# Optimization experiments

Hardware: AMD Instinct MI355X
Metric: run time of the kernel (lower is better)

## Reference

```python
"""One inference step of a hybrid diffusion / flow-matching backbone (2 trunk layers).

Layer 0 (even): parallel head groups of
  A = grouped-query attention (8 q heads / 2 kv heads, head_dim 64, per-head RMS-normed q/k,
      2-D axial rotary over the latent grid, swept in 128-query blocks) and
  B = bidirectional multi-scale retention (8 heads, dk = dv = 64, chunkwise-recurrent, one scan per
      direction with its own learned decays, GroupNorm + swish gate),
  sharing one combined input projection and one output projection.
Layer 1 (odd): parallel head groups of
  C = differential attention (4 heads, two 64-d q/k maps per head, 128-d values, learned lambda, subln) and
  D = windowed grouped-query attention (8 q / 2 kv heads, |i-j| <= 128, learned per-head sink logit, banded blocks).
Every layer: adaLN-modulated pre-RMSNorm, residual adds, then a PEER channel mixer
(16384 single-neuron experts, 8 product-key heads, top-16). One final RMSNorm.
Context tokens form an un-noised prefix: modulated by c_ctx, they read only context tokens;
latent tokens read all context tokens plus latent tokens.

Inputs:
  x_prompt (BATCH, SEQ, D_MODEL)         context tokens of group (i)
  x_sample (DEC_BATCH, DEC_SEQ, D_MODEL) latent tokens of group (ii)
  c (DEC_BATCH, D_MODEL), c_ctx (D_MODEL,)
  cache_a_k, cache_a_v  (DEC_BATCH, N_EVEN, A_KV_HEADS, PAST_LEN, HEAD_DIM)
  state_ret_fwd, state_ret_bwd (DEC_BATCH, N_EVEN, B_HEADS, B_DK, B_DV)
  cache_c_k (DEC_BATCH, N_ODD, 2*C_HEADS, PAST_LEN, HEAD_DIM), cache_c_v (DEC_BATCH, N_ODD, C_HEADS, PAST_LEN, C_VDIM)
  cache_d_k, cache_d_v  (DEC_BATCH, N_ODD, D_KV_HEADS, PAST_LEN, HEAD_DIM)
  followed by the weights.
Output tuple:
  (y_prompt (BATCH, SEQ, D_MODEL), y_sample (DEC_BATCH, DEC_SEQ, D_MODEL),
   new_a_k, new_a_v (BATCH, N_EVEN, A_KV_HEADS, SEQ, HEAD_DIM),
   new_ret_fwd, new_ret_bwd (BATCH, N_EVEN, B_HEADS, B_DK, B_DV),
   new_c_k (BATCH, N_ODD, 2*C_HEADS, SEQ, HEAD_DIM), new_c_v (BATCH, N_ODD, C_HEADS, SEQ, C_VDIM),
   new_d_k, new_d_v (BATCH, N_ODD, D_KV_HEADS, SEQ, HEAD_DIM))
"""
import math
import jax, jax.numpy as jnp
from jax import lax
import numpy as np

D_MODEL = 1024
BATCH = 16
SEQ = 256
DEPTH = 2
DEC_BATCH = 4
DEC_SEQ = 1024
PAST_LEN = 256

GRID_W = 64
HEAD_DIM = 64
N_EVEN = (DEPTH + 1) // 2
N_ODD = DEPTH // 2
A_HEADS = 8
A_KV_HEADS = 2
A_GROUP = A_HEADS // A_KV_HEADS
B_HEADS = 8
B_DK = 64
B_DV = 64
C_HEADS = 4
C_VDIM = 2 * HEAD_DIM
D_HEADS = 8
D_KV_HEADS = 2
D_GROUP = D_HEADS // D_KV_HEADS
WINDOW = 128
Q_BLOCK = 128
RET_CHUNK = 128
ROPE_BASE = 10000.0
ROPE_PAIRS = HEAD_DIM // 4
EVEN_WIDTHS = (A_HEADS * HEAD_DIM, A_KV_HEADS * HEAD_DIM, A_KV_HEADS * HEAD_DIM,
               B_HEADS * B_DK, B_HEADS * B_DK, B_HEADS * B_DV, B_HEADS * B_DV)
EVEN_IN = A_HEADS * HEAD_DIM + 2 * A_KV_HEADS * HEAD_DIM + 2 * B_HEADS * B_DK + 2 * B_HEADS * B_DV
ODD_WIDTHS = (C_HEADS * 2 * HEAD_DIM, C_HEADS * 2 * HEAD_DIM, C_HEADS * C_VDIM,
              D_HEADS * HEAD_DIM, D_KV_HEADS * HEAD_DIM, D_KV_HEADS * HEAD_DIM)
ODD_IN = 4 * C_HEADS * HEAD_DIM + C_HEADS * C_VDIM + D_HEADS * HEAD_DIM + 2 * D_KV_HEADS * HEAD_DIM
MIX_WIDTH = A_HEADS * HEAD_DIM + B_HEADS * B_DV
PEER_HEADS = 8
PEER_NKEYS = 128
PEER_N = PEER_NKEYS * PEER_NKEYS
PEER_TOPK = 16
PEER_QDIM = 256
PEER_HALF = PEER_QDIM // 2
PEER_BLOCK = 128
EPS = 1e-6
NEG_INF = -1e30
F32 = jnp.float32


def rmsnorm(x, g):
    xf = x.astype(F32)
    y = xf * lax.rsqrt(jnp.mean(xf * xf, axis=-1, keepdims=True) + EPS)
    return (y * g.astype(F32)).astype(x.dtype)


def head_norm(x):
    xf = x.astype(F32)
    mu = jnp.mean(xf, axis=-1, keepdims=True)
    var = jnp.mean(jnp.square(xf - mu), axis=-1, keepdims=True)
    return (xf - mu) * lax.rsqrt(var + EPS)


def ada(x, gain, shift, scale):
    return rmsnorm(x, gain) * (1.0 + scale[:, None, :]) + shift[:, None, :]


def split_cols(t, widths):
    points, acc = [], 0
    for w in widths[:-1]:
        acc += w
        points.append(acc)
    return jnp.split(t, points, axis=-1)


def to_heads(t, n_heads):
    bsz, L, _ = t.shape
    return t.reshape(bsz, L, n_heads, -1).transpose(0, 2, 1, 3)


def axial_rope_tables(n_tokens):
    rows = n_tokens // GRID_W
    row = jnp.repeat(jnp.arange(rows, dtype=F32), GRID_W)
    col = jnp.tile(jnp.arange(GRID_W, dtype=F32), rows)
    inv = ROPE_BASE ** (-jnp.arange(ROPE_PAIRS, dtype=F32) / ROPE_PAIRS)
    ang = jnp.concatenate([row[:, None] * inv, col[:, None] * inv], axis=-1)
    return jnp.cos(ang), jnp.sin(ang)


def apply_rope(x, cos, sin):
    half = x.shape[-1] // 2
    x1 = x[..., :half].astype(F32)
    x2 = x[..., half:].astype(F32)
    return jnp.concatenate([x1 * cos - x2 * sin, x1 * sin + x2 * cos], axis=-1).astype(x.dtype)


def block_attn(q, k, v, sink=None):
    bsz, hkv, grp, lq, d = q.shape
    nb = lq // Q_BLOCK
    scale = d ** -0.5
    qs = jnp.moveaxis(q.reshape(bsz, hkv, grp, nb, Q_BLOCK, d), 3, 0)

    def one_block(qb):
        s = jnp.einsum('bhgqd,bhkd->bhgqk', qb, k).astype(F32) * scale
        if sink is not None:
            s0 = jnp.broadcast_to(sink.astype(F32)[None, :, :, None, None], (bsz, hkv, grp, Q_BLOCK, 1))
            s = jnp.concatenate([s0, s], axis=-1)
        p = jax.nn.softmax(s, axis=-1)
        if sink is not None:
            p = p[..., 1:]
        return jnp.einsum('bhgqk,bhkd->bhgqd', p.astype(v.dtype), v)

    o = lax.map(one_block, qs)
    return jnp.moveaxis(o, 0, 3).reshape(bsz, hkv, grp, lq, d)


def diff_attn(q, k, v, lam):
    bsz, h, _, lq, d = q.shape
    nb = lq // Q_BLOCK
    qs = jnp.moveaxis(q.reshape(bsz, h, 2, nb, Q_BLOCK, d), 3, 0)

    def one_block(qb):
        s = jnp.einsum('bhcqd,bhckd->bhcqk', qb, k).astype(F32) * (d ** -0.5)
        p = jax.nn.softmax(s, axis=-1)
        a = p[:, :, 0] - lam * p[:, :, 1]
        return jnp.einsum('bhqk,bhkv->bhqv', a.astype(v.dtype), v)

    o = lax.map(one_block, qs)
    return jnp.moveaxis(o, 0, 2).reshape(bsz, h, lq, v.shape[-1])


def window_attn(q, k, v, k_ctx, v_ctx, sink):
    bsz, hkv, grp, L, d = q.shape
    nb = L // Q_BLOCK
    lc = k_ctx.shape[2]
    scale = d ** -0.5
    qb = q.reshape(bsz, hkv, grp, nb, Q_BLOCK, d)

    def band(t):
        tp = jnp.pad(t, ((0, 0), (0, 0), (Q_BLOCK, Q_BLOCK), (0, 0))).reshape(bsz, hkv, nb + 2, Q_BLOCK, d)
        return jnp.concatenate([tp[:, :, :-2], tp[:, :, 1:-1], tp[:, :, 2:]], axis=3)

    kb, vb = band(k), band(v)
    qi = jnp.arange(Q_BLOCK)
    kj = jnp.arange(3 * Q_BLOCK)
    rel = qi[:, None] + Q_BLOCK - kj[None, :]
    key_pos = jnp.arange(nb)[:, None] * Q_BLOCK - Q_BLOCK + kj[None, :]
    mask = (jnp.abs(rel) <= WINDOW)[None] & ((key_pos >= 0) & (key_pos < L))[:, None, :]
    s_band = jnp.where(mask, jnp.einsum('bhgnqd,bhnkd->bhgnqk', qb, kb).astype(F32) * scale, NEG_INF)
    s_ctx = jnp.einsum('bhgnqd,bhcd->bhgnqc', qb, k_ctx).astype(F32) * scale
    s_sink = jnp.broadcast_to(sink.astype(F32)[None, :, :, None, None, None], (bsz, hkv, grp, nb, Q_BLOCK, 1))
    p = jax.nn.softmax(jnp.concatenate([s_sink, s_ctx, s_band], axis=-1), axis=-1)
    o = (jnp.einsum('bhgnqc,bhcd->bhgnqd', p[..., 1:1 + lc].astype(v.dtype), v_ctx)
         + jnp.einsum('bhgnqk,bhnkd->bhgnqd', p[..., 1 + lc:].astype(v.dtype), vb))
    return o.reshape(bsz, hkv, grp, L, d)


def retention(q, k, v, log_gamma, s0, inclusive):
    bsz, h, L, _ = q.shape
    dv = v.shape[-1]
    n = L // RET_CHUNK
    idx = jnp.arange(RET_CHUNK, dtype=F32)
    diff = idx[:, None] - idx[None, :]
    keep = (diff >= 0) if inclusive else (diff > 0)
    intra = jnp.where(keep, jnp.exp(jnp.where(keep, diff, 0.0) * log_gamma[:, None, None]), 0.0)
    q_dec = jnp.exp((idx + 1.0) * log_gamma[:, None])
    k_dec = jnp.exp((RET_CHUNK - 1.0 - idx) * log_gamma[:, None])
    c_dec = jnp.exp(RET_CHUNK * log_gamma)

    def chunks(t):
        return jnp.moveaxis(t.astype(F32).reshape(bsz, h, n, RET_CHUNK, t.shape[-1]), 2, 0)

    def step(s, blk):
        qc, kc, vc = blk
        o = (jnp.einsum('bhqk,bhkv->bhqv', jnp.einsum('bhqd,bhkd->bhqk', qc, kc) * intra, vc)
             + jnp.einsum('bhqd,bhdv->bhqv', qc * q_dec[..., None], s))
        s = s * c_dec[:, None, None] + jnp.einsum('bhkd,bhkv->bhdv', kc * k_dec[..., None], vc)
        return s, o

    s, o = lax.scan(step, s0.astype(F32), (chunks(q), chunks(k), chunks(v)))
    return jnp.moveaxis(o, 0, 2).reshape(bsz, h, L, dv), s


def even_mixer(h, w_in, w_out, q_gain, k_gain, decay_fwd, decay_bwd, cache):
    bsz, L, _ = h.shape
    aq, ak, av, rq, rk, rv, rg = split_cols(h @ w_in, EVEN_WIDTHS)
    aq = rmsnorm(aq.reshape(bsz, L, A_KV_HEADS, A_GROUP, HEAD_DIM), q_gain).transpose(0, 2, 3, 1, 4)
    ak = rmsnorm(ak.reshape(bsz, L, A_KV_HEADS, HEAD_DIM), k_gain).transpose(0, 2, 1, 3)
    av = av.reshape(bsz, L, A_KV_HEADS, HEAD_DIM).transpose(0, 2, 1, 3)
    rq = to_heads(rq, B_HEADS)
    rk = to_heads(rk, B_HEADS) * (B_DK ** -0.5)
    rv = to_heads(rv, B_HEADS)
    lg_f = jax.nn.log_sigmoid(decay_fwd.astype(F32))
    lg_b = jax.nn.log_sigmoid(decay_bwd.astype(F32))
    if cache is None:
        a_out = block_attn(aq, ak, av)
        s0_f = jnp.zeros((bsz, B_HEADS, B_DK, B_DV), F32)
        s0_b = jnp.zeros((bsz, B_HEADS, B_DK, B_DV), F32)
    else:
        ck, cv, s0_f, s0_b = cache
        cos, sin = axial_rope_tables(L)
        a_out = block_attn(apply_rope(aq, cos, sin),
                           jnp.concatenate([ck, apply_rope(ak, cos, sin)], axis=2),
                           jnp.concatenate([cv, av], axis=2))
    o_f, s_f = retention(rq, rk, rv, lg_f, s0_f, True)
    o_b, s_b = retention(rq[:, :, ::-1], rk[:, :, ::-1], rv[:, :, ::-1], lg_b, s0_b, False)
    r = head_norm(o_f + o_b[:, :, ::-1]).astype(h.dtype)
    r = r.transpose(0, 2, 1, 3).reshape(bsz, L, B_HEADS * B_DV) * jax.nn.silu(rg)
    a_out = a_out.transpose(0, 3, 1, 2, 4).reshape(bsz, L, A_HEADS * HEAD_DIM)
    out = jnp.concatenate([a_out, r], axis=-1) @ w_out
    if cache is None:
        return out, (ak, av, s_f.astype(h.dtype), s_b.astype(h.dtype))
    return out, None


def odd_mixer(h, w_in, w_out, lq1, lk1, lq2, lk2, subln, sink, lam_init, cache):
    bsz, L, _ = h.shape
    cq, ck, cv, dq, dk, dv = split_cols(h @ w_in, ODD_WIDTHS)
    cq = cq.reshape(bsz, L, C_HEADS, 2, HEAD_DIM).transpose(0, 2, 3, 1, 4)
    ck = ck.reshape(bsz, L, C_HEADS, 2, HEAD_DIM).transpose(0, 2, 3, 1, 4)
    cv = cv.reshape(bsz, L, C_HEADS, C_VDIM).transpose(0, 2, 1, 3)
    dq = dq.reshape(bsz, L, D_KV_HEADS, D_GROUP, HEAD_DIM).transpose(0, 2, 3, 1, 4)
    dk = dk.reshape(bsz, L, D_KV_HEADS, HEAD_DIM).transpose(0, 2, 1, 3)
    dv = dv.reshape(bsz, L, D_KV_HEADS, HEAD_DIM).transpose(0, 2, 1, 3)
    lam = (jnp.exp(jnp.sum(lq1.astype(F32) * lk1.astype(F32)))
           - jnp.exp(jnp.sum(lq2.astype(F32) * lk2.astype(F32))) + lam_init)
    sink = sink.reshape(D_KV_HEADS, D_GROUP)
    if cache is None:
        c_out = diff_attn(cq, ck, cv, lam)
        d_out = block_attn(dq, dk, dv, sink)
        new_ctx = (ck.reshape(bsz, 2 * C_HEADS, L, HEAD_DIM), cv, dk, dv)
    else:
        cache_ck, cache_cv, cache_dk, cache_dv = cache
        lc = cache_ck.shape[2]
        cos, sin = axial_rope_tables(L)
        c_out = diff_attn(apply_rope(cq, cos, sin),
                          jnp.concatenate([cache_ck.reshape(bsz, C_HEADS, 2, lc, HEAD_DIM), apply_rope(ck, cos, sin)], axis=3),
                          jnp.concatenate([cache_cv, cv], axis=2), lam)
        d_out = window_attn(apply_rope(dq, cos, sin), apply_rope(dk, cos, sin), dv, cache_dk, cache_dv, sink)
        new_ctx = None
    c_out = rmsnorm(c_out, subln) * (1.0 - lam_init)
    c_out = c_out.transpose(0, 2, 1, 3).reshape(bsz, L, C_HEADS * C_VDIM)
    d_out = d_out.transpose(0, 3, 1, 2, 4).reshape(bsz, L, D_HEADS * HEAD_DIM)
    out = jnp.concatenate([c_out, d_out], axis=-1) @ w_out
    return out, new_ctx


def peer(h, w_q, sub_keys, u, v):
    bsz, L, dm = h.shape
    t = bsz * L
    x = h.reshape(t, dm)
    q = (x @ w_q).reshape(t, PEER_HEADS, 2, PEER_HALF)
    s = jnp.einsum('thcd,hcnd->thcn', q, sub_keys).astype(F32)
    s1, i1 = lax.top_k(s[:, :, 0], PEER_TOPK)
    s2, i2 = lax.top_k(s[:, :, 1], PEER_TOPK)
    cand = (s1[..., :, None] + s2[..., None, :]).reshape(t, PEER_HEADS, PEER_TOPK * PEER_TOPK)
    cidx = (i1[..., :, None] * PEER_NKEYS + i2[..., None, :]).reshape(t, PEER_HEADS, PEER_TOPK * PEER_TOPK)
    top_s, pos = lax.top_k(cand, PEER_TOPK)
    idx = jnp.take_along_axis(cidx, pos, axis=-1)
    g = jax.nn.softmax(top_s, axis=-1)
    nblk = t // PEER_BLOCK

    def one_block(blk):
        xb, ib, gb = blk
        a = jnp.einsum('td,thkd->thk', xb, u[ib])
        w = (gb * jax.nn.gelu(a.astype(F32))).astype(v.dtype)
        return jnp.einsum('thk,thkd->td', w, v[ib])

    out = lax.map(one_block, (x.reshape(nblk, PEER_BLOCK, dm),
                              idx.reshape(nblk, PEER_BLOCK, PEER_HEADS, PEER_TOPK),
                              g.reshape(nblk, PEER_BLOCK, PEER_HEADS, PEER_TOPK)))
    return out.reshape(bsz, L, dm)


def setup_inputs(seed: int = 0) -> dict:
    key = jax.random.key(seed)
    ks = iter(jax.random.split(key, 48))

    def nrm(shape, s):
        return s * jax.random.normal(next(ks), shape, F32)

    gam = 1.0 - 2.0 ** (-5.0 - np.arange(B_HEADS, dtype=np.float32))
    decay_logit = jnp.asarray(np.log(gam / (1.0 - gam)), dtype=F32)
    return {
        'x_prompt': nrm((BATCH, SEQ, D_MODEL), 1.0),
        'x_sample': nrm((DEC_BATCH, DEC_SEQ, D_MODEL), 1.0),
        'c': nrm((DEC_BATCH, D_MODEL), 1.0),
        'c_ctx': nrm((D_MODEL,), 1.0),
        'cache_a_k': nrm((DEC_BATCH, N_EVEN, A_KV_HEADS, PAST_LEN, HEAD_DIM), 1.0),
        'cache_a_v': nrm((DEC_BATCH, N_EVEN, A_KV_HEADS, PAST_LEN, HEAD_DIM), 1.0),
        'state_ret_fwd': nrm((DEC_BATCH, N_EVEN, B_HEADS, B_DK, B_DV), 0.5),
        'state_ret_bwd': nrm((DEC_BATCH, N_EVEN, B_HEADS, B_DK, B_DV), 0.5),
        'cache_c_k': nrm((DEC_BATCH, N_ODD, 2 * C_HEADS, PAST_LEN, HEAD_DIM), 1.0),
        'cache_c_v': nrm((DEC_BATCH, N_ODD, C_HEADS, PAST_LEN, C_VDIM), 1.0),
        'cache_d_k': nrm((DEC_BATCH, N_ODD, D_KV_HEADS, PAST_LEN, HEAD_DIM), 1.0),
        'cache_d_v': nrm((DEC_BATCH, N_ODD, D_KV_HEADS, PAST_LEN, HEAD_DIM), 1.0),
        'mod_w': nrm((DEPTH, D_MODEL, 6 * D_MODEL), 0.5 * D_MODEL ** -0.5),
        'mod_b': nrm((DEPTH, 6 * D_MODEL), 0.01),
        'norm_mix': 1.0 + nrm((DEPTH, D_MODEL), 0.05),
        'norm_ffn': 1.0 + nrm((DEPTH, D_MODEL), 0.05),
        'norm_final': 1.0 + nrm((D_MODEL,), 0.05),
        'ev_w_in': nrm((N_EVEN, D_MODEL, EVEN_IN), D_MODEL ** -0.5),
        'ev_w_out': nrm((N_EVEN, MIX_WIDTH, D_MODEL), MIX_WIDTH ** -0.5),
        'a_q_norm': 1.0 + nrm((N_EVEN, HEAD_DIM), 0.05),
        'a_k_norm': 1.0 + nrm((N_EVEN, HEAD_DIM), 0.05),
        'ret_decay_fwd': decay_logit + nrm((N_EVEN, B_HEADS), 0.05),
        'ret_decay_bwd': decay_logit + nrm((N_EVEN, B_HEADS), 0.05),
        'od_w_in': nrm((N_ODD, D_MODEL, ODD_IN), D_MODEL ** -0.5),
        'od_w_out': nrm((N_ODD, MIX_WIDTH, D_MODEL), MIX_WIDTH ** -0.5),
        'c_lambda_q1': nrm((N_ODD, HEAD_DIM), 0.1),
        'c_lambda_k1': nrm((N_ODD, HEAD_DIM), 0.1),
        'c_lambda_q2': nrm((N_ODD, HEAD_DIM), 0.1),
        'c_lambda_k2': nrm((N_ODD, HEAD_DIM), 0.1),
        'c_subln': 1.0 + nrm((N_ODD, C_VDIM), 0.05),
        'd_sink': nrm((N_ODD, D_HEADS), 0.5),
        'peer_w_q': nrm((DEPTH, D_MODEL, PEER_HEADS * PEER_QDIM), D_MODEL ** -0.5),
        'peer_subkeys': nrm((DEPTH, PEER_HEADS, 2, PEER_NKEYS, PEER_HALF), PEER_HALF ** -0.5),
        'peer_u': nrm((DEPTH, PEER_N, D_MODEL), D_MODEL ** -0.5),
        'peer_v': nrm((DEPTH, PEER_N, D_MODEL), 0.25),
    }


def reference(x_prompt, x_sample, c, c_ctx,
              cache_a_k, cache_a_v, state_ret_fwd, state_ret_bwd,
              cache_c_k, cache_c_v, cache_d_k, cache_d_v,
              mod_w, mod_b, norm_mix, norm_ffn, norm_final,
              ev_w_in, ev_w_out, a_q_norm, a_k_norm, ret_decay_fwd, ret_decay_bwd,
              od_w_in, od_w_out, c_lambda_q1, c_lambda_k1, c_lambda_q2, c_lambda_k2, c_subln, d_sink,
              peer_w_q, peer_subkeys, peer_u, peer_v):
    xp, xs = x_prompt, x_sample
    new_ak, new_av, new_sf, new_sb = [], [], [], []
    new_ck, new_cv, new_dk, new_dv = [], [], [], []
    for layer in range(DEPTH):
        e = layer // 2
        mod_p = jnp.split(jax.nn.silu(c_ctx)[None, :] @ mod_w[layer] + mod_b[layer], 6, axis=-1)
        mod_s = jnp.split(jax.nn.silu(c) @ mod_w[layer] + mod_b[layer], 6, axis=-1)
        hp = ada(xp, norm_mix[layer], mod_p[0], mod_p[1])
        hs = ada(xs, norm_mix[layer], mod_s[0], mod_s[1])
        if layer % 2 == 0:
            out_p, ctx = even_mixer(hp, ev_w_in[e], ev_w_out[e], a_q_norm[e], a_k_norm[e],
                                    ret_decay_fwd[e], ret_decay_bwd[e], None)
            new_ak.append(ctx[0]); new_av.append(ctx[1]); new_sf.append(ctx[2]); new_sb.append(ctx[3])
            out_s, _ = even_mixer(hs, ev_w_in[e], ev_w_out[e], a_q_norm[e], a_k_norm[e],
                                  ret_decay_fwd[e], ret_decay_bwd[e],
                                  (cache_a_k[:, e], cache_a_v[:, e], state_ret_fwd[:, e], state_ret_bwd[:, e]))
        else:
            lam_init = 0.8 - 0.6 * math.exp(-0.3 * layer)
            out_p, ctx = odd_mixer(hp, od_w_in[e], od_w_out[e], c_lambda_q1[e], c_lambda_k1[e],
                                   c_lambda_q2[e], c_lambda_k2[e], c_subln[e], d_sink[e], lam_init, None)
            new_ck.append(ctx[0]); new_cv.append(ctx[1]); new_dk.append(ctx[2]); new_dv.append(ctx[3])
            out_s, _ = odd_mixer(hs, od_w_in[e], od_w_out[e], c_lambda_q1[e], c_lambda_k1[e],
                                 c_lambda_q2[e], c_lambda_k2[e], c_subln[e], d_sink[e], lam_init,
                                 (cache_c_k[:, e], cache_c_v[:, e], cache_d_k[:, e], cache_d_v[:, e]))
        xp = xp + mod_p[2][:, None, :] * out_p
        xs = xs + mod_s[2][:, None, :] * out_s
        xp = xp + mod_p[5][:, None, :] * peer(ada(xp, norm_ffn[layer], mod_p[3], mod_p[4]),
                                              peer_w_q[layer], peer_subkeys[layer], peer_u[layer], peer_v[layer])
        xs = xs + mod_s[5][:, None, :] * peer(ada(xs, norm_ffn[layer], mod_s[3], mod_s[4]),
                                              peer_w_q[layer], peer_subkeys[layer], peer_u[layer], peer_v[layer])
    y_prompt = rmsnorm(xp, norm_final)
    y_sample = rmsnorm(xs, norm_final)
    new_a_k = jnp.stack(new_ak, axis=1)
    new_a_v = jnp.stack(new_av, axis=1)
    new_ret_fwd = jnp.stack(new_sf, axis=1)
    new_ret_bwd = jnp.stack(new_sb, axis=1)
    new_c_k = jnp.stack(new_ck, axis=1)
    new_c_v = jnp.stack(new_cv, axis=1)
    new_d_k = jnp.stack(new_dk, axis=1)
    new_d_v = jnp.stack(new_dv, axis=1)
    return (y_prompt, y_sample, new_a_k, new_a_v, new_ret_fwd, new_ret_bwd, new_c_k, new_c_v, new_d_k, new_d_v)
```

## Files before the change

### kernel.hip

```cpp
#include <hip/hip_runtime.h>
#include <hip/hip_cooperative_groups.h>
#include <cstdio>
namespace cg = cooperative_groups;

#ifndef MULTI_LAUNCH
#define MULTI_LAUNCH 0
#endif

typedef unsigned short u16;
typedef __attribute__((ext_vector_type(8))) short bf16x8;
typedef __attribute__((ext_vector_type(16))) float f32x16;
typedef __attribute__((ext_vector_type(4))) unsigned u32x4;

#define DEV __device__ __forceinline__

constexpr size_t OUT_AK = 8388608, OUT_AV = 8912896, OUT_RF = 9437184, OUT_RB = 9961472,
                 OUT_CK = 10485760, OUT_CV = 12582912, OUT_DK = 14680064, OUT_DV = 15204352;
constexpr float LAM_INIT = 0.35550906f;

struct Params {
  const float *xp, *xs, *c, *cctx, *cak, *cav, *srf, *srb, *cck, *ccv, *cdk, *cdv;
  const float *mod_w, *mod_b, *norm_mix, *norm_ffn, *norm_final;
  const float *ev_w_in, *ev_w_out, *a_q_norm, *a_k_norm, *rdf, *rdb;
  const float *od_w_in, *od_w_out, *lq1, *lk1, *lq2, *lk2, *subln, *dsink;
  const float *peer_wq, *peer_sk, *peer_u, *peer_v;
  float* out;
  float *MOD, *ROPEC, *ROPES, *X, *SC;
  u16 *WT_EVIN, *WT_EVOUT, *WT_ODIN, *WT_ODOUT, *WT_PQ, *SUBK, *U16, *V16, *H, *MIX, *Q1, *Q2, *SG;
  u16 *KA, *VA, *RK, *RV, *KC, *VC, *KD, *VD, *PQ;
  unsigned* BAR;
  unsigned char *U8, *V8; float *SU, *SV;
};

DEV u16 f2bf(float f) { unsigned u = __float_as_uint(f); u += 0x7fffu + ((u >> 16) & 1u); return (u16)(u >> 16); }
DEV float bf2f(unsigned b) { return __uint_as_float(b << 16); }
DEV unsigned pack2(float a, float b) { return (unsigned)f2bf(a) | ((unsigned)f2bf(b) << 16); }
DEV float bflo(unsigned w) { return __uint_as_float(w << 16); }
DEV float bfhi(unsigned w) { return __uint_as_float(w & 0xffff0000u); }
DEV float silu_f(float v) { return v / (1.f + __expf(-v)); }
DEV float gelu_tanh(float a) {
  float z = 0.7978845608f * (a + 0.044715f * a * a * a);
  float e = __expf(2.f * z);
  float th = 1.f - 2.f / (e + 1.f);
  return 0.5f * a * (1.f + th);
}
template <int CTRL> DEV float dpp_f(float v) {
  return __int_as_float(__builtin_amdgcn_update_dpp(0, __float_as_int(v), CTRL, 0xF, 0xF, true));
}
template <int CTRL> DEV unsigned dpp_u(unsigned v) {
  return (unsigned)__builtin_amdgcn_update_dpp(0, (int)v, CTRL, 0xF, 0xF, true);
}
DEV float row_sum16(float v) {
  v += dpp_f<0xB1>(v); v += dpp_f<0x4E>(v); v += dpp_f<0x141>(v); v += dpp_f<0x140>(v); return v;
}
DEV float row_max16(float v) {
  v = fmaxf(v, dpp_f<0xB1>(v)); v = fmaxf(v, dpp_f<0x4E>(v)); v = fmaxf(v, dpp_f<0x141>(v)); v = fmaxf(v, dpp_f<0x140>(v)); return v;
}
DEV float rlane(float v, int l) { return __int_as_float(__builtin_amdgcn_readlane(__float_as_int(v), l)); }
DEV float wave_sum(float v) {
  v = row_sum16(v);
  return (rlane(v, 0) + rlane(v, 16)) + (rlane(v, 32) + rlane(v, 48));
}
DEV unsigned wave_max_u(unsigned v) {
  v = max(v, dpp_u<0xB1>(v)); v = max(v, dpp_u<0x4E>(v)); v = max(v, dpp_u<0x141>(v)); v = max(v, dpp_u<0x140>(v));
  unsigned a = (unsigned)__builtin_amdgcn_readlane((int)v, 0), b = (unsigned)__builtin_amdgcn_readlane((int)v, 16);
  unsigned c = (unsigned)__builtin_amdgcn_readlane((int)v, 32), d = (unsigned)__builtin_amdgcn_readlane((int)v, 48);
  return max(max(a, b), max(c, d));
}
DEV float half_sum32(float v) { v = row_sum16(v); return v + __shfl_xor(v, 16); }
DEV unsigned fkey(float f) { unsigned u = __float_as_uint(f); return (u & 0x80000000u) ? ~u : (u | 0x80000000u); }
DEV f32x16 mfma32(bf16x8 a, bf16x8 b, f32x16 c) { return __builtin_amdgcn_mfma_f32_32x32x16_bf16(a, b, c, 0, 0, 0); }
DEV void zero16(f32x16& v) {
#pragma unroll
  for (int i = 0; i < 16; i++) v[i] = 0.f;
}
DEV size_t kvoff(bool smp, int b, int hh, int tpos, int H, int DW, int LS, int off) {
  return smp ? (size_t)4096 * H * DW + ((size_t)(b * H + hh) * LS + off + tpos) * DW
             : ((size_t)(b * H + hh) * 256 + tpos) * DW;
}


DEV float wave_max_f(float v) {
  v = row_max16(v);
  return fmaxf(fmaxf(rlane(v, 0), rlane(v, 16)), fmaxf(rlane(v, 32), rlane(v, 48)));
}
DEV int wave_sum_i(int v) {
  v += (int)dpp_u<0xB1>((unsigned)v); v += (int)dpp_u<0x4E>((unsigned)v); v += (int)dpp_u<0x141>((unsigned)v); v += (int)dpp_u<0x140>((unsigned)v);
  return (__builtin_amdgcn_readlane(v, 0) + __builtin_amdgcn_readlane(v, 16)) + (__builtin_amdgcn_readlane(v, 32) + __builtin_amdgcn_readlane(v, 48));
}
DEV int mbcnt64(unsigned long long m) { return (int)__builtin_amdgcn_mbcnt_hi((unsigned)(m >> 32), __builtin_amdgcn_mbcnt_lo((unsigned)m, 0u)); }
template <bool SGN> DEV void prep_quant(const float* __restrict__ src, unsigned char* __restrict__ dst, float* __restrict__ scale, int row0) {
  int lane = threadIdx.x & 63, wave = threadIdx.x >> 6;
  for (int rr = wave; rr < 16; rr += 4) {
    int row = row0 + rr;
    const float* x = src + (size_t)row * 1024;
    float4 v[4]; float mx = 0.f;
#pragma unroll
    for (int i = 0; i < 4; i++) {
      v[i] = *(const float4*)(x + (i * 64 + lane) * 4);
      mx = fmaxf(mx, fmaxf(fmaxf(fabsf(v[i].x), fabsf(v[i].y)), fmaxf(fabsf(v[i].z), fabsf(v[i].w))));
    }
    mx = wave_max_f(mx);
    float inv = mx > 0.f ? 127.f / mx : 0.f;
    unsigned w[4];
#pragma unroll
    for (int i = 0; i < 4; i++) {
      int off = SGN ? 0 : 128;
      unsigned b0 = (unsigned)((int)rintf(v[i].x * inv) + off) & 255u, b1 = (unsigned)((int)rintf(v[i].y * inv) + off) & 255u;
      unsigned b2 = (unsigned)((int)rintf(v[i].z * inv) + off) & 255u, b3 = (unsigned)((int)rintf(v[i].w * inv) + off) & 255u;
      w[i] = b0 | (b1 << 8) | (b2 << 16) | (b3 << 24);
    }
    *(uint4*)(dst + (size_t)row * 1024 + lane * 16) = make_uint4(w[0], w[1], w[2], w[3]);
    if (lane == 0) scale[row] = mx * (1.f / 127.f);
  }
}

DEV void prep_transpose(const float* __restrict__ W, int N, u16* __restrict__ Wt, int tile, float* sm) {
  int ntn = N >> 6; int kt = tile / ntn, nt = tile % ntn;
  int k0 = kt * 64, n0 = nt * 64; int t = threadIdx.x;
#pragma unroll
  for (int i = 0; i < 4; i++) {
    int k = (t >> 4) + 16 * i; int c4 = (t & 15) * 4;
    float4 v = *(const float4*)(W + (size_t)(k0 + k) * N + n0 + c4);
    sm[k * 65 + c4] = v.x; sm[k * 65 + c4 + 1] = v.y; sm[k * 65 + c4 + 2] = v.z; sm[k * 65 + c4 + 3] = v.w;
  }
  __syncthreads();
  int n = t >> 2, kc = (t & 3) * 16;
  unsigned pk[8];
#pragma unroll
  for (int j = 0; j < 8; j++) pk[j] = pack2(sm[(kc + 2 * j) * 65 + n], sm[(kc + 2 * j + 1) * 65 + n]);
  uint4* dst = (uint4*)(Wt + (size_t)(n0 + n) * 1024 + k0 + kc);
  dst[0] = make_uint4(pk[0], pk[1], pk[2], pk[3]);
  dst[1] = make_uint4(pk[4], pk[5], pk[6], pk[7]);
  __syncthreads();
}
DEV void conv_item(const float* __restrict__ src, u16* __restrict__ dst) {
  int t = threadIdx.x;
#pragma unroll
  for (int i = 0; i < 8; i++) {
    int e = (i * 256 + t) * 8;
    float4 a = *(const float4*)(src + e), b = *(const float4*)(src + e + 4);
    *(uint4*)(dst + e) = make_uint4(pack2(a.x, a.y), pack2(a.z, a.w), pack2(b.x, b.y), pack2(b.z, b.w));
  }
}
DEV void prep_mod(const Params& p, int it, float* sm) {
  int l = it / 96, n0 = (it % 96) * 64; int t = threadIdx.x;
  float* sc = sm;
  for (int i = t; i < 5120; i += 256) {
    int b = i >> 10, k = i & 1023;
    float v = (b == 0) ? p.cctx[k] : p.c[(b - 1) * 1024 + k];
    sc[i] = silu_f(v);
  }
  __syncthreads();
  int col = t & 63, kg = t >> 6;
  float a0 = 0, a1 = 0, a2 = 0, a3 = 0, a4 = 0;
  const float* w = p.mod_w + (size_t)l * 1024 * 6144 + n0 + col;
  for (int k = kg; k < 1024; k += 4) {
    float wv = w[(size_t)k * 6144];
    a0 += sc[k] * wv; a1 += sc[1024 + k] * wv; a2 += sc[2048 + k] * wv; a3 += sc[3072 + k] * wv; a4 += sc[4096 + k] * wv;
  }
  float* red = sm + 5120;
  red[(kg * 5 + 0) * 64 + col] = a0; red[(kg * 5 + 1) * 64 + col] = a1; red[(kg * 5 + 2) * 64 + col] = a2;
  red[(kg * 5 + 3) * 64 + col] = a3; red[(kg * 5 + 4) * 64 + col] = a4;
  __syncthreads();
  if (t < 64) {
#pragma unroll
    for (int b = 0; b < 5; b++) {
      float s = red[(0 * 5 + b) * 64 + t] + red[(1 * 5 + b) * 64 + t] + red[(2 * 5 + b) * 64 + t] + red[(3 * 5 + b) * 64 + t];
      p.MOD[(size_t)(l * 5 + b) * 6144 + n0 + t] = s + p.mod_b[l * 6144 + n0 + t];
    }
  }
  __syncthreads();
}
DEV void prep_cache(const Params& p, int it) {
  const float* src; u16* dst;
  if (it < 8)       { int ch = it;      src = p.cak + (size_t)ch * 16384; dst = p.KA + (size_t)4096 * 2 * 64 + (size_t)ch * 1280 * 64; }
  else if (it < 16) { int ch = it - 8;  src = p.cav + (size_t)ch * 16384; dst = p.VA + (size_t)4096 * 2 * 64 + (size_t)ch * 1280 * 64; }
  else if (it < 48) { int ch = it - 16; src = p.cck + (size_t)ch * 16384; dst = p.KC + (size_t)4096 * 8 * 64 + (size_t)ch * 1280 * 64; }
  else if (it < 80) { int ch = (it - 48) >> 1, hf = (it - 48) & 1;
                      src = p.ccv + (size_t)ch * 32768 + hf * 16384; dst = p.VC + (size_t)4096 * 4 * 128 + (size_t)ch * 1280 * 128 + hf * 16384; }
  else if (it < 88) { int ch = it - 80; src = p.cdk + (size_t)ch * 16384; dst = p.KD + (size_t)4096 * 2 * 64 + (size_t)ch * 1280 * 64; }
  else              { int ch = it - 88; src = p.cdv + (size_t)ch * 16384; dst = p.VD + (size_t)4096 * 2 * 64 + (size_t)ch * 1280 * 64; }
  conv_item(src, dst);
}
DEV void prep_rope(const Params& p, int it) {
  for (int i = 0; i < 16; i++) {
    int idx = it * 4096 + i * 256 + threadIdx.x;
    int tpos = idx >> 5, a = idx & 31;
    float pos = (a < 16) ? (float)(tpos >> 6) : (float)(tpos & 63);
    float inv = exp2f(-(float)(a & 15) * (13.287712379549449f / 16.f));
    float ang = pos * inv;
    p.ROPEC[idx] = __cosf(ang); p.ROPES[idx] = __sinf(ang);
  }
}
constexpr int PREP_T0 = 704, PREP_T1 = PREP_T0 + 256, PREP_T2 = PREP_T1 + 576, PREP_T3 = PREP_T2 + 256, PREP_T4 = PREP_T3 + 1024;
constexpr int PREP_U = PREP_T4 + 2048, PREP_V = PREP_U + 2048, PREP_SK = PREP_V + 32, PREP_CA = PREP_SK + 96, PREP_RO = PREP_CA + 8, PREP_MOD = PREP_RO + 192;
DEV void phase_prep(const Params& p, int bid, int nb, char* smem) {
  float* sm = (float*)smem;
  for (int it0 = bid; it0 < PREP_MOD; it0 += nb) {
    int it = (it0 < 192) ? (PREP_RO + it0) : (it0 - 192);
    if (it < PREP_T0) prep_transpose(p.ev_w_in, 2816, p.WT_EVIN, it, sm);
    else if (it < PREP_T1) prep_transpose(p.ev_w_out, 1024, p.WT_EVOUT, it - PREP_T0, sm);
    else if (it < PREP_T2) prep_transpose(p.od_w_in, 2304, p.WT_ODIN, it - PREP_T1, sm);
    else if (it < PREP_T3) prep_transpose(p.od_w_out, 1024, p.WT_ODOUT, it - PREP_T2, sm);
    else if (it < PREP_T4) { int j = it - PREP_T3; int l = j >> 9; prep_transpose(p.peer_wq + (size_t)l * 1024 * 2048, 2048, p.WT_PQ + (size_t)l * 2048 * 1024, j & 511, sm); }
    else if (it < PREP_U) prep_quant<true>(p.peer_u, p.U8, p.SU, (it - PREP_T4) * 16);
    else if (it < PREP_V) prep_quant<false>(p.peer_v, p.V8, p.SV, (it - PREP_U) * 16);
    else if (it < PREP_SK) { size_t o = (size_t)(it - PREP_V) * 16384; conv_item(p.peer_sk + o, p.SUBK + o); }
    else if (it < PREP_CA) prep_cache(p, it - PREP_SK);
    else if (it < PREP_RO) prep_rope(p, it - PREP_CA);
    else prep_mod(p, it - PREP_RO, sm);
  }
}

DEV void phase_ada(const Params& p, int layer, const float* __restrict__ gain, int shift_i, int scale_i, bool from_input, int bid, int nb) {
  int wave = threadIdx.x >> 6, lane = threadIdx.x & 63;
  for (int T = bid * 4 + wave; T < 8192; T += nb * 4) {
    const float* xr = from_input ? (T < 4096 ? p.xp + (size_t)T * 1024 : p.xs + (size_t)(T - 4096) * 1024) : p.X + (size_t)T * 1024;
    int mb = T < 4096 ? 0 : 1 + ((T - 4096) >> 10);
    const float* md = p.MOD + (size_t)(layer * 5 + mb) * 6144;
    float4 v[4]; float ss = 0;
#pragma unroll
    for (int i = 0; i < 4; i++) { v[i] = *(const float4*)(xr + (i * 64 + lane) * 4); ss += v[i].x * v[i].x + v[i].y * v[i].y + v[i].z * v[i].z + v[i].w * v[i].w; }
    ss = wave_sum(ss);
    float rstd = rsqrtf(ss * (1.f / 1024.f) + 1e-6f);
#pragma unroll
    for (int i = 0; i < 4; i++) {
      int col = (i * 64 + lane) * 4;
      float4 g = *(const float4*)(gain + col), sh = *(const float4*)(md + shift_i * 1024 + col), sc = *(const float4*)(md + scale_i * 1024 + col);
      float y0 = v[i].x * rstd * g.x * (1.f + sc.x) + sh.x, y1 = v[i].y * rstd * g.y * (1.f + sc.y) + sh.y;
      float y2 = v[i].z * rstd * g.z * (1.f + sc.z) + sh.z, y3 = v[i].w * rstd * g.w * (1.f + sc.w) + sh.w;
      *(uint2*)(p.H + (size_t)T * 1024 + col) = make_uint2(pack2(y0, y1), pack2(y2, y3));
    }
  }
}

#define GLOAD8(PA, PB) \
  ra0 = *(const u32x4*)(PA); ra1 = *(const u32x4*)((PA) + sa32); ra2 = *(const u32x4*)((PA) + 2 * sa32); ra3 = *(const u32x4*)((PA) + 3 * sa32); \
  rb0 = *(const u32x4*)(PB); rb1 = *(const u32x4*)((PB) + sb32); rb2 = *(const u32x4*)((PB) + 2 * sb32); rb3 = *(const u32x4*)((PB) + 3 * sb32);
#define GLOAD8N(PA, PB) \
  na0 = *(const u32x4*)(PA); na1 = *(const u32x4*)((PA) + sa32); na2 = *(const u32x4*)((PA) + 2 * sa32); na3 = *(const u32x4*)((PA) + 3 * sa32); \
  nb0 = *(const u32x4*)(PB); nb1 = *(const u32x4*)((PB) + sb32); nb2 = *(const u32x4*)((PB) + 2 * sb32); nb3 = *(const u32x4*)((PB) + 3 * sb32);
#define GSTORE8(BUF) { u16* wa_ = (u16*)(smem + (BUF) * 36864) + lrow * 72 + lkc; u16* wb_ = wa_ + 128 * 72; \
  *(u32x4*)(wa_) = ra0; *(u32x4*)(wa_ + 32 * 72) = ra1; *(u32x4*)(wa_ + 64 * 72) = ra2; *(u32x4*)(wa_ + 96 * 72) = ra3; \
  *(u32x4*)(wb_) = rb0; *(u32x4*)(wb_ + 32 * 72) = rb1; *(u32x4*)(wb_ + 64 * 72) = rb2; *(u32x4*)(wb_ + 96 * 72) = rb3; }
DEV void gemm_tile(const u16* __restrict__ A, int lda, const u16* __restrict__ B, int ldb, int K, char* smem, f32x16 (&acc)[2][2]) {
  int t = threadIdx.x, lane = t & 63, wave = t >> 6, r = lane & 31, h = lane >> 5;
  int wm = wave >> 1, wn = wave & 1;
  int lrow = t >> 3, lkc = (t & 7) * 8;
  const u16* ap = A + (size_t)lrow * lda + lkc;
  const u16* bp = B + (size_t)lrow * ldb + lkc;
  size_t sa32 = (size_t)32 * lda, sb32 = (size_t)32 * ldb;
  u32x4 ra0, ra1, ra2, ra3, rb0, rb1, rb2, rb3;
  u32x4 na0, na1, na2, na3, nb0, nb1, nb2, nb3;
  int nk = K >> 6;
  GLOAD8(ap, bp)
  __syncthreads();
  GSTORE8(0)
  if (nk > 1) { GLOAD8(ap + 64, bp + 64) }
  na0 = ra0; na1 = ra1; na2 = ra2; na3 = ra3; nb0 = rb0; nb1 = rb1; nb2 = rb2; nb3 = rb3;
  __syncthreads();
  for (int kt = 0; kt < nk; kt++) {
    if (kt + 2 < nk) { GLOAD8N(ap + (kt + 2) * 64, bp + (kt + 2) * 64) }
    const u16* sA = (const u16*)(smem + (kt & 1) * 36864); const u16* sB = sA + 128 * 72;
#pragma unroll
    for (int kk = 0; kk < 4; kk++) {
      bf16x8 a0 = *(const bf16x8*)(sA + (wm * 64 + r) * 72 + kk * 16 + h * 8);
      bf16x8 a1 = *(const bf16x8*)(sA + (wm * 64 + 32 + r) * 72 + kk * 16 + h * 8);
      bf16x8 b0 = *(const bf16x8*)(sB + (wn * 64 + r) * 72 + kk * 16 + h * 8);
      bf16x8 b1 = *(const bf16x8*)(sB + (wn * 64 + 32 + r) * 72 + kk * 16 + h * 8);
      acc[0][0] = mfma32(a0, b0, acc[0][0]); acc[0][1] = mfma32(a0, b1, acc[0][1]);
      acc[1][0] = mfma32(a1, b0, acc[1][0]); acc[1][1] = mfma32(a1, b1, acc[1][1]);
    }
    if (kt + 1 < nk) { GSTORE8((kt + 1) & 1) }
    __syncthreads();
    ra0 = na0; ra1 = na1; ra2 = na2; ra3 = na3; rb0 = nb0; rb1 = nb1; rb2 = nb2; rb3 = nb3;
  }
  __syncthreads();
  float* Cs = (float*)smem;
#pragma unroll
  for (int i = 0; i < 2; i++)
#pragma unroll
    for (int j = 0; j < 2; j++)
#pragma unroll
      for (int g = 0; g < 16; g++)
        Cs[(wm * 64 + i * 32 + (g & 3) + 8 * (g >> 2) + 4 * h) * 128 + wn * 64 + j * 32 + r] = acc[i][j][g];
  __syncthreads();
}

template <class Epi>
DEV void gemm_phase(const u16* A, int lda, const u16* Bt, int ldb, int K, int MT, int NTl, int bid, int nb, char* smem, Epi epi) {
  for (int it = bid; it < MT * NTl; it += nb) {
    int mt = it / NTl, nt = it % NTl;
    f32x16 acc[2][2];
    zero16(acc[0][0]); zero16(acc[0][1]); zero16(acc[1][0]); zero16(acc[1][1]);
    gemm_tile(A + (size_t)mt * 128 * lda, lda, Bt + (size_t)nt * 128 * ldb, ldb, K, smem, acc);
    epi(mt * 128, nt * 128, (const float*)smem);
  }
}

DEV void tok_decode(int T, bool& smp, int& b, int& tpos) {
  smp = T >= 4096;
  if (!smp) { b = T >> 8; tpos = T & 255; } else { b = (T - 4096) >> 10; tpos = (T - 4096) & 1023; }
}
DEV void rope_pair(const Params& p, float& x, float& y, int tpos, int d) {
  float px = __shfl_xor(x, 16), py = __shfl_xor(y, 16);
  int a = d & 31;
  float c0 = p.ROPEC[tpos * 32 + a], c1 = p.ROPEC[tpos * 32 + a + 1];
  float s0 = p.ROPES[tpos * 32 + a], s1 = p.ROPES[tpos * 32 + a + 1];
  if (d < 32) { x = x * c0 - px * s0; y = y * c1 - py * s1; }
  else        { x = px * s0 + x * c0; y = py * s1 + y * c1; }
}

DEV void epi_inproj0(const Params& p, int m0, int n0, const float* Cs) {
  int lane = threadIdx.x & 63, wave = threadIdx.x >> 6;
  for (int rr = wave; rr < 128; rr += 4) {
    int T = m0 + rr; bool smp; int b, tpos; tok_decode(T, smp, b, tpos);
    float2 c = *(const float2*)(Cs + rr * 128 + lane * 2);
    int col = n0 + lane * 2; int d = col & 63;
    if (n0 < 640) {
      float ss = half_sum32(c.x * c.x + c.y * c.y);
      float rstd = rsqrtf(ss * (1.f / 64.f) + 1e-6f);
      const float* g = (n0 < 512) ? p.a_q_norm : p.a_k_norm;
      c.x *= rstd * g[d]; c.y *= rstd * g[d + 1];
      if (smp) rope_pair(p, c.x, c.y, tpos, d);
      if (n0 < 512) {
        *(unsigned*)(p.Q1 + (size_t)T * 512 + col) = pack2(c.x * 0.125f, c.y * 0.125f);
      } else {
        int hh = (col - 512) >> 6;
        *(unsigned*)(p.KA + kvoff(smp, b, hh, tpos, 2, 64, 1280, 256) + d) = pack2(c.x, c.y);
        if (!smp) *(float2*)(p.out + OUT_AK + ((size_t)(b * 2 + hh) * 256 + tpos) * 64 + d) = c;
      }
    } else if (n0 < 768) {
      int hh = (col - 640) >> 6;
      *(unsigned*)(p.VA + kvoff(smp, b, hh, tpos, 2, 64, 1280, 256) + d) = pack2(c.x, c.y);
      if (!smp) *(float2*)(p.out + OUT_AV + ((size_t)(b * 2 + hh) * 256 + tpos) * 64 + d) = c;
    } else if (n0 < 1280) {
      *(unsigned*)(p.Q2 + (size_t)T * 512 + (col - 768)) = pack2(c.x, c.y);
    } else if (n0 < 1792) {
      int hh = (col - 1280) >> 6;
      *(unsigned*)(p.RK + kvoff(smp, b, hh, tpos, 8, 64, 1024, 0) + d) = pack2(c.x * 0.125f, c.y * 0.125f);
    } else if (n0 < 2304) {
      int hh = (col - 1792) >> 6;
      *(unsigned*)(p.RV + kvoff(smp, b, hh, tpos, 8, 64, 1024, 0) + d) = pack2(c.x, c.y);
    } else {
      *(unsigned*)(p.SG + (size_t)T * 512 + (col - 2304)) = pack2(silu_f(c.x), silu_f(c.y));
    }
  }
}
DEV void epi_inproj1(const Params& p, int m0, int n0, const float* Cs) {
  int lane = threadIdx.x & 63, wave = threadIdx.x >> 6;
  for (int rr = wave; rr < 128; rr += 4) {
    int T = m0 + rr; bool smp; int b, tpos; tok_decode(T, smp, b, tpos);
    float2 c = *(const float2*)(Cs + rr * 128 + lane * 2);
    int col = n0 + lane * 2; int d = col & 63;
    if (n0 < 512) {
      if (smp) rope_pair(p, c.x, c.y, tpos, d);
      *(unsigned*)(p.Q1 + (size_t)T * 512 + col) = pack2(c.x * 0.125f, c.y * 0.125f);
    } else if (n0 < 1024) {
      int mp = (col - 512) >> 6;
      if (!smp) *(float2*)(p.out + OUT_CK + ((size_t)(b * 8 + mp) * 256 + tpos) * 64 + d) = c;
      if (smp) rope_pair(p, c.x, c.y, tpos, d);
      *(unsigned*)(p.KC + kvoff(smp, b, mp, tpos, 8, 64, 1280, 256) + d) = pack2(c.x, c.y);
    } else if (n0 < 1536) {
      int hh = (col - 1024) >> 7; int dd = (col - 1024) & 127;
      if (!smp) *(float2*)(p.out + OUT_CV + ((size_t)(b * 4 + hh) * 256 + tpos) * 128 + dd) = c;
      *(unsigned*)(p.VC + kvoff(smp, b, hh, tpos, 4, 128, 1280, 256) + dd) = pack2(c.x, c.y);
    } else if (n0 < 2048) {
      if (smp) rope_pair(p, c.x, c.y, tpos, d);
      *(unsigned*)(p.Q2 + (size_t)T * 512 + (col - 1536)) = pack2(c.x * 0.125f, c.y * 0.125f);
    } else if (n0 < 2176) {
      int hh = (col - 2048) >> 6;
      if (!smp) *(float2*)(p.out + OUT_DK + ((size_t)(b * 2 + hh) * 256 + tpos) * 64 + d) = c;
      if (smp) rope_pair(p, c.x, c.y, tpos, d);
      *(unsigned*)(p.KD + kvoff(smp, b, hh, tpos, 2, 64, 1280, 256) + d) = pack2(c.x, c.y);
    } else {
      int hh = (col - 2176) >> 6;
      if (!smp) *(float2*)(p.out + OUT_DV + ((size_t)(b * 2 + hh) * 256 + tpos) * 64 + d) = c;
      *(unsigned*)(p.VD + kvoff(smp, b, hh, tpos, 2, 64, 1280, 256) + d) = pack2(c.x, c.y);
    }
  }
}
DEV void epi_outproj(const Params& p, int layer, int m0, int n0, const float* Cs) {
  int lane = threadIdx.x & 63, wave = threadIdx.x >> 6;
  for (int rr = wave; rr < 128; rr += 4) {
    int T = m0 + rr;
    int mb = T < 4096 ? 0 : 1 + ((T - 4096) >> 10);
    const float* xr = (layer == 0) ? (T < 4096 ? p.xp + (size_t)T * 1024 : p.xs + (size_t)(T - 4096) * 1024) : p.X + (size_t)T * 1024;
    float2 c = *(const float2*)(Cs + rr * 128 + lane * 2);
    int col = n0 + lane * 2;
    float2 x = *(const float2*)(xr + col);
    float2 g = *(const float2*)(p.MOD + (size_t)(layer * 5 + mb) * 6144 + 2048 + col);
    x.x += g.x * c.x; x.y += g.y * c.y;
    *(float2*)(p.X + (size_t)T * 1024 + col) = x;
  }
}

constexpr int ATT_BUF = 37888;
struct TileRegs { u32x4 k0, k1, k2, k3, v0, v1, v2, v3; };
template <int DV, bool TWOK> DEV TileRegs tile_load(const u16* __restrict__ k, const u16* __restrict__ k2, const u16* __restrict__ v) {
  int t = threadIdx.x, lane = t & 63, wave = t >> 6;
  TileRegs R;
  u32x4 z = {0u, 0u, 0u, 0u};
  R.k0 = *(const u32x4*)(k + t * 8); R.k1 = *(const u32x4*)(k + (t + 256) * 8);
  if (TWOK) { R.k2 = *(const u32x4*)(k2 + t * 8); R.k3 = *(const u32x4*)(k2 + (t + 256) * 8); } else { R.k2 = z; R.k3 = z; }
  R.v0 = *(const u32x4*)(v + (size_t)lane * DV + wave * 8); R.v1 = *(const u32x4*)(v + (size_t)lane * DV + (wave + 4) * 8);
  if (DV == 128) { R.v2 = *(const u32x4*)(v + (size_t)lane * DV + (wave + 8) * 8); R.v3 = *(const u32x4*)(v + (size_t)lane * DV + (wave + 12) * 8); } else { R.v2 = z; R.v3 = z; }
  return R;
}
DEV void store8t(u16* d, u32x4 x) {
  d[0 * 76] = (u16)(x[0] & 0xffff); d[1 * 76] = (u16)(x[0] >> 16);
  d[2 * 76] = (u16)(x[1] & 0xffff); d[3 * 76] = (u16)(x[1] >> 16);
  d[4 * 76] = (u16)(x[2] & 0xffff); d[5 * 76] = (u16)(x[2] >> 16);
  d[6 * 76] = (u16)(x[3] & 0xffff); d[7 * 76] = (u16)(x[3] >> 16);
}
template <int DV, bool TWOK> DEV void tile_store(const TileRegs R, char* buf) {
  int t = threadIdx.x, lane = t & 63, wave = t >> 6;
  u16* sK = (u16*)buf; u16* sK2 = sK + 64 * 72; u16* sVT = sK + 2 * 64 * 72;
  int key = t >> 3, dc = t & 7;
  *(u32x4*)(sK + key * 72 + dc * 8) = R.k0; *(u32x4*)(sK + (key + 32) * 72 + dc * 8) = R.k1;
  if (TWOK) { *(u32x4*)(sK2 + key * 72 + dc * 8) = R.k2; *(u32x4*)(sK2 + (key + 32) * 72 + dc * 8) = R.k3; }
  store8t(sVT + (wave * 8) * 76 + lane, R.v0); store8t(sVT + ((wave + 4) * 8) * 76 + lane, R.v1);
  if (DV == 128) { store8t(sVT + ((wave + 8) * 8) * 76 + lane, R.v2); store8t(sVT + ((wave + 12) * 8) * 76 + lane, R.v3); }
}
DEV void load_ident_k(u16* sK) {
  int t = threadIdx.x;
#pragma unroll
  for (int i = 0; i < 2; i++) {
    int c = t + 256 * i; int key = c >> 3, dc = c & 7;
    unsigned w[4] = {0u, 0u, 0u, 0u};
    uint4 z = make_uint4(0u, 0u, 0u, 0u);
    if (dc == (key >> 3)) {
      int e = key & 7; unsigned one = (e & 1) ? 0x3F800000u : 0x00003F80u;
      if ((e >> 1) == 0) z.x = one; else if ((e >> 1) == 1) z.y = one; else if ((e >> 1) == 2) z.z = one; else z.w = one;
    }
    (void)w;
    *(uint4*)(sK + key * 72 + dc * 8) = z;
  }
}
DEV void load_state_v(const float* __restrict__ S0, u16* sVT) {
  int lane = threadIdx.x & 63, wave = threadIdx.x >> 6;
#pragma unroll
  for (int i = 0; i < 2; i++) {
    int dc = wave + 4 * i;
    float4 a = *(const float4*)(S0 + lane * 64 + dc * 8), b = *(const float4*)(S0 + lane * 64 + dc * 8 + 4);
    u16* d = sVT + (dc * 8) * 76 + lane;
    d[0 * 76] = f2bf(a.x); d[1 * 76] = f2bf(a.y); d[2 * 76] = f2bf(a.z); d[3 * 76] = f2bf(a.w);
    d[4 * 76] = f2bf(b.x); d[5 * 76] = f2bf(b.y); d[6 * 76] = f2bf(b.z); d[7 * 76] = f2bf(b.w);
  }
}
template <int DV, class F>
DEV void attn_compute(const bf16x8 (&qf)[4], f32x16 (&o)[DV / 32], const u16* sK, const u16* sVT, F&& xform) {
  int lane = threadIdx.x & 63, r = lane & 31, h = lane >> 5;
  f32x16 st[2]; zero16(st[0]); zero16(st[1]);
#pragma unroll
  for (int sub = 0; sub < 2; sub++)
#pragma unroll
    for (int kk = 0; kk < 4; kk++) {
      bf16x8 kf = *(const bf16x8*)(sK + (sub * 32 + r) * 72 + kk * 16 + h * 8);
      st[sub] = mfma32(kf, qf[kk], st[sub]);
    }
  xform(st);
  bf16x8 pf[2][2];
#pragma unroll
  for (int sub = 0; sub < 2; sub++)
#pragma unroll
    for (int s = 0; s < 2; s++) {
      u32x4 w;
      w[0] = pack2(st[sub][8 * s + 0], st[sub][8 * s + 1]); w[1] = pack2(st[sub][8 * s + 2], st[sub][8 * s + 3]);
      w[2] = pack2(st[sub][8 * s + 4], st[sub][8 * s + 5]); w[3] = pack2(st[sub][8 * s + 6], st[sub][8 * s + 7]);
      pf[sub][s] = __builtin_bit_cast(bf16x8, w);
    }
#pragma unroll
  for (int ds = 0; ds < DV / 32; ds++)
#pragma unroll
    for (int sub = 0; sub < 2; sub++)
#pragma unroll
      for (int s = 0; s < 2; s++) {
        const u16* vp = sVT + (ds * 32 + r) * 76 + sub * 32 + s * 16 + 4 * h;
        uint2 lo = *(const uint2*)vp, hi = *(const uint2*)(vp + 8);
        u32x4 w; w[0] = lo.x; w[1] = lo.y; w[2] = hi.x; w[3] = hi.y;
        o[ds] = mfma32(__builtin_bit_cast(bf16x8, w), pf[sub][s], o[ds]);
      }
}
template <int DV, class F>
DEV void attn_compute_sub(const bf16x8 (&qf)[4], f32x16 (&o)[DV / 32], const u16* sK, const u16* sVT, F&& xform) {
  int lane = threadIdx.x & 63, r = lane & 31, h = lane >> 5;
#pragma unroll
  for (int sub = 0; sub < 2; sub++) {
    f32x16 st; zero16(st);
#pragma unroll
    for (int kk = 0; kk < 4; kk++) {
      bf16x8 kf = *(const bf16x8*)(sK + (sub * 32 + r) * 72 + kk * 16 + h * 8);
      st = mfma32(kf, qf[kk], st);
    }
    xform(sub, st);
    bf16x8 pf[2];
#pragma unroll
    for (int s2 = 0; s2 < 2; s2++) {
      u32x4 w;
      w[0] = pack2(st[8 * s2 + 0], st[8 * s2 + 1]); w[1] = pack2(st[8 * s2 + 2], st[8 * s2 + 3]);
      w[2] = pack2(st[8 * s2 + 4], st[8 * s2 + 5]); w[3] = pack2(st[8 * s2 + 6], st[8 * s2 + 7]);
      pf[s2] = __builtin_bit_cast(bf16x8, w);
    }
#pragma unroll
    for (int ds = 0; ds < DV / 32; ds++)
#pragma unroll
      for (int s2 = 0; s2 < 2; s2++) {
        const u16* vp = sVT + (ds * 32 + r) * 76 + sub * 32 + s2 * 16 + 4 * h;
        uint2 lo = *(const uint2*)vp, hi = *(const uint2*)(vp + 8);
        u32x4 w; w[0] = lo.x; w[1] = lo.y; w[2] = hi.x; w[3] = hi.y;
        o[ds] = mfma32(__builtin_bit_cast(bf16x8, w), pf[s2], o[ds]);
      }
  }
}
template <int DV>
DEV void softmax_xform1(f32x16& st, f32x16 (&o)[DV / 32], float& m, float& l) {
  float mx = -1e30f;
#pragma unroll
  for (int g = 0; g < 16; g++) mx = fmaxf(mx, st[g]);
  mx = fmaxf(mx, __shfl_xor(mx, 32));
  float mnew = fmaxf(m, mx);
  float alpha = __expf(m - mnew);
  m = mnew;
  float ls = 0.f;
#pragma unroll
  for (int g = 0; g < 16; g++) { float pv = __expf(st[g] - mnew); st[g] = pv; ls += pv; }
  l = l * alpha + ls;
#pragma unroll
  for (int ds = 0; ds < DV / 32; ds++)
#pragma unroll
    for (int g = 0; g < 16; g++) o[ds][g] *= alpha;
}
template <int DV, bool TWOK, class PF, class XF, class XF1>
DEV void attn_loop(int n, PF&& ptrs, const bf16x8 (&qf)[4], f32x16 (&o)[DV / 32], char* smem, XF&& xf, XF1&& xf1) {
  int wave = threadIdx.x >> 6;
  int kofs = (TWOK && wave >= 2) ? 64 * 72 : 0;
  TileRegs R, Rn;
  const u16 *kp, *kp2, *vp;
  ptrs(0, kp, kp2, vp); R = tile_load<DV, TWOK>(kp, kp2, vp);
  __syncthreads();
  tile_store<DV, TWOK>(R, smem);
  if (n > 1) { ptrs(1, kp, kp2, vp); R = tile_load<DV, TWOK>(kp, kp2, vp); }
  Rn = R;
  __syncthreads();
  constexpr bool DEEP = (DV == 64);
  for (int ti = 0; ti < n; ti++) {
    if (DEEP) { if (ti + 2 < n) { ptrs(ti + 2, kp, kp2, vp); Rn = tile_load<DV, TWOK>(kp, kp2, vp); } }
    char* buf = smem + (ti & 1) * ATT_BUF;
    if constexpr (DV == 128) attn_compute_sub<DV>(qf, o, (const u16*)buf + kofs, (const u16*)buf + 2 * 64 * 72, [&](int sub, f32x16& st) { xf1(ti, sub, st); });
    else attn_compute<DV>(qf, o, (const u16*)buf + kofs, (const u16*)buf + 2 * 64 * 72, [&](f32x16 (&st)[2]) { xf(ti, st); });
    if (ti + 1 < n) tile_store<DV, TWOK>(R, smem + ((ti + 1) & 1) * ATT_BUF);
    if (DEEP) { __syncthreads(); R = Rn; }
    else { if (ti + 2 < n) { ptrs(ti + 2, kp, kp2, vp); R = tile_load<DV, TWOK>(kp, kp2, vp); } __syncthreads(); }
  }
}
template <int DV>
DEV void softmax_xform(f32x16 (&st)[2], f32x16 (&o)[DV / 32], float& m, float& l, bool masked, int kpos0, int qpos) {
  int h = (threadIdx.x & 63) >> 5;
  float mx = -1e30f;
#pragma unroll
  for (int sub = 0; sub < 2; sub++)
#pragma unroll
    for (int g = 0; g < 16; g++) {
      float s = st[sub][g];
      if (masked) {
        int j = kpos0 + sub * 32 + (g & 3) + 8 * (g >> 2) + 4 * h;
        int dl = qpos - j; if (dl < 0) dl = -dl;
        if (dl > 128) s = -1e30f;
        st[sub][g] = s;
      }
      mx = fmaxf(mx, s);
    }
  mx = fmaxf(mx, __shfl_xor(mx, 32));
  float mnew = fmaxf(m, mx);
  float alpha = __expf(m - mnew);
  m = mnew;
  float ls = 0.f;
#pragma unroll
  for (int sub = 0; sub < 2; sub++)
#pragma unroll
    for (int g = 0; g < 16; g++) { float pv = __expf(st[sub][g] - mnew); st[sub][g] = pv; ls += pv; }
  l = l * alpha + ls;
#pragma unroll
  for (int ds = 0; ds < DV / 32; ds++)
#pragma unroll
    for (int g = 0; g < 16; g++) o[ds][g] *= alpha;
}

template <int DV, bool TWOK>
DEV void attn_softmax_job(const Params& p, const u16* Q, int Tq0, int qcol, const u16* kb, const u16* kb2, const u16* vb,
                          int nplain, int band_lo, int band_hi, int qpos0, bool use_sink, float sinkv,
                          f32x16 (&o)[DV / 32], char* smem) {
  int lane = threadIdx.x & 63, wave = threadIdx.x >> 6, r = lane & 31, h = lane >> 5;
  int qrow = TWOK ? (wave & 1) * 32 : wave * 32;
  bf16x8 qf[4];
#pragma unroll
  for (int kk = 0; kk < 4; kk++) qf[kk] = *(const bf16x8*)(Q + (size_t)(Tq0 + qrow + r) * 512 + qcol + kk * 16 + h * 8);
#pragma unroll
  for (int ds = 0; ds < DV / 32; ds++) zero16(o[ds]);
  float m = use_sink ? sinkv : -1e30f;
  float l = (use_sink && h == 0) ? 1.f : 0.f;
  int qpos = qpos0 + qrow + r;
  int ntot = nplain + (band_hi - band_lo);
  attn_loop<DV, TWOK>(ntot,
    [&](int ti, const u16*& kp, const u16*& kp2, const u16*& vp) {
      int key0 = (ti >= nplain) ? (256 + (band_lo + ti - nplain) * 64) : ti * 64;
      kp = kb + (size_t)key0 * 64; kp2 = kb2 + (size_t)key0 * 64; vp = vb + (size_t)key0 * DV;
    }, qf, o, smem,
    [&](int ti, f32x16 (&st)[2]) {
      bool masked = ti >= nplain;
      int kpos0 = (band_lo + ti - nplain) * 64;
      softmax_xform<DV>(st, o, m, l, masked, kpos0, qpos);
    },
    [&](int ti, int sub, f32x16& st) { softmax_xform1<DV>(st, o, m, l); });
  float lt = l + __shfl_xor(l, 32);
  float inv = 1.f / lt;
#pragma unroll
  for (int ds = 0; ds < DV / 32; ds++)
#pragma unroll
    for (int g = 0; g < 16; g++) o[ds][g] *= inv;
}
DEV void store_o64(const Params& p, const f32x16 (&o)[2], int Tq0, int mixcol) {
  int lane = threadIdx.x & 63, wave = threadIdx.x >> 6, r = lane & 31, h = lane >> 5;
  int T = Tq0 + wave * 32 + r;
#pragma unroll
  for (int ds = 0; ds < 2; ds++)
#pragma unroll
    for (int g4 = 0; g4 < 4; g4++) {
      int d0 = ds * 32 + 8 * g4 + 4 * h;
      *(uint2*)(p.MIX + (size_t)T * 1024 + mixcol + d0) =
          make_uint2(pack2(o[ds][4 * g4], o[ds][4 * g4 + 1]), pack2(o[ds][4 * g4 + 2], o[ds][4 * g4 + 3]));
    }
}

DEV void ret_job(const Params& p, bool smp, int b, int hh, int qb, char* smem) {
  u16* sK = (u16*)smem; u16* sVT = sK + 2 * 64 * 72;
  int lane = threadIdx.x & 63, wave = threadIdx.x >> 6, r = lane & 31, h = lane >> 5;
  int L = smp ? 1024 : 256;
  int Tq0 = (smp ? 4096 + b * 1024 : b * 256) + qb * 128;
  const u16* kb = p.RK + kvoff(smp, b, hh, 0, 8, 64, 1024, 0);
  const u16* vb = p.RV + kvoff(smp, b, hh, 0, 8, 64, 1024, 0);
  float xf = p.rdf[hh], xb = p.rdb[hh];
  float lf2 = -log1pf(__expf(-xf)) * 1.4426950408889634f;
  float lb2 = -log1pf(__expf(-xb)) * 1.4426950408889634f;
  bf16x8 qf[4];
#pragma unroll
  for (int kk = 0; kk < 4; kk++) qf[kk] = *(const bf16x8*)(p.Q2 + (size_t)(Tq0 + wave * 32 + r) * 512 + hh * 64 + kk * 16 + h * 8);
  f32x16 o[2]; zero16(o[0]); zero16(o[1]);
  int qpos = qb * 128 + wave * 32 + r;
  int nt = L / 64;
  attn_loop<64, false>(nt,
    [&](int ti, const u16*& kp, const u16*& kp2, const u16*& vp) { kp = kb + (size_t)ti * 4096; kp2 = kp; vp = vb + (size_t)ti * 4096; },
    qf, o, smem,
    [&](int ti, f32x16 (&st)[2]) {
      int kpos0 = ti * 64;
#pragma unroll
      for (int sub = 0; sub < 2; sub++)
#pragma unroll
        for (int g = 0; g < 16; g++) {
          int j = kpos0 + sub * 32 + (g & 3) + 8 * (g >> 2) + 4 * h;
          int dl = qpos - j;
          float e = dl >= 0 ? lf2 * (float)dl : lb2 * (float)(-dl);
          st[sub][g] *= exp2f(e);
        }
    },
    [&](int ti, int sub, f32x16& st) {});
  if (smp) {
    for (int dir = 0; dir < 2; dir++) {
      const float* S0 = (dir == 0 ? p.srf : p.srb) + (size_t)(b * 8 + hh) * 4096;
      float rs = dir == 0 ? exp2f(lf2 * (float)(qpos + 1)) : exp2f(lb2 * (float)(L - qpos));
      __syncthreads();
      load_ident_k(sK);
      load_state_v(S0, sVT);
      __syncthreads();
      attn_compute<64>(qf, o, sK, sVT, [&](f32x16 (&st)[2]) {
#pragma unroll
        for (int sub = 0; sub < 2; sub++)
#pragma unroll
          for (int g = 0; g < 16; g++) st[sub][g] *= rs;
      });
    }
  }
  float sum = 0.f;
#pragma unroll
  for (int ds = 0; ds < 2; ds++)
#pragma unroll
    for (int g = 0; g < 16; g++) sum += o[ds][g];
  sum += __shfl_xor(sum, 32);
  float mean = sum * (1.f / 64.f);
  float vs = 0.f;
#pragma unroll
  for (int ds = 0; ds < 2; ds++)
#pragma unroll
    for (int g = 0; g < 16; g++) { float dlt = o[ds][g] - mean; vs += dlt * dlt; }
  vs += __shfl_xor(vs, 32);
  float rstd = rsqrtf(vs * (1.f / 64.f) + 1e-6f);
  int T = Tq0 + wave * 32 + r;
#pragma unroll
  for (int ds = 0; ds < 2; ds++)
#pragma unroll
    for (int g4 = 0; g4 < 4; g4++) {
      int d0 = ds * 32 + 8 * g4 + 4 * h;
      uint2 gt = *(const uint2*)(p.SG + (size_t)T * 512 + hh * 64 + d0);
      float y0 = (o[ds][4 * g4] - mean) * rstd * bflo(gt.x), y1 = (o[ds][4 * g4 + 1] - mean) * rstd * bfhi(gt.x);
      float y2 = (o[ds][4 * g4 + 2] - mean) * rstd * bflo(gt.y), y3 = (o[ds][4 * g4 + 3] - mean) * rstd * bfhi(gt.y);
      *(uint2*)(p.MIX + (size_t)T * 1024 + 512 + hh * 64 + d0) = make_uint2(pack2(y0, y1), pack2(y2, y3));
    }
}
DEV void ret_state_job(const Params& p, int b, int hh, int dir, char* smem) {
  u16* sKk = (u16*)smem; u16* sVv = sKk + 64 * 64;
  int t = threadIdx.x;
  const u16* kb = p.RK + kvoff(false, b, hh, 0, 8, 64, 1024, 0);
  const u16* vb = p.RV + kvoff(false, b, hh, 0, 8, 64, 1024, 0);
  float xx = dir == 0 ? p.rdf[hh] : p.rdb[hh];
  float lg2 = -log1pf(__expf(-xx)) * 1.4426950408889634f;
  int dk = t >> 2, dvc = (t & 3) * 16;
  float acc[16];
#pragma unroll
  for (int i = 0; i < 16; i++) acc[i] = 0.f;
  for (int ch = 0; ch < 4; ch++) {
    __syncthreads();
#pragma unroll
    for (int i = 0; i < 2; i++) {
      int c = t + 256 * i;
      *(uint4*)(sKk + c * 8) = *(const uint4*)(kb + (size_t)ch * 4096 + c * 8);
      *(uint4*)(sVv + c * 8) = *(const uint4*)(vb + (size_t)ch * 4096 + c * 8);
    }
    __syncthreads();
    for (int jj = 0; jj < 64; jj++) {
      int j = ch * 64 + jj;
      float w = exp2f(lg2 * (float)(dir == 0 ? 255 - j : j));
      float kv = bf2f(sKk[jj * 64 + dk]) * w;
      const uint4* vp = (const uint4*)(sVv + jj * 64 + dvc);
      uint4 v0 = vp[0], v1 = vp[1];
      acc[0] += kv * bflo(v0.x); acc[1] += kv * bfhi(v0.x); acc[2] += kv * bflo(v0.y); acc[3] += kv * bfhi(v0.y);
      acc[4] += kv * bflo(v0.z); acc[5] += kv * bfhi(v0.z); acc[6] += kv * bflo(v0.w); acc[7] += kv * bfhi(v0.w);
      acc[8] += kv * bflo(v1.x); acc[9] += kv * bfhi(v1.x); acc[10] += kv * bflo(v1.y); acc[11] += kv * bfhi(v1.y);
      acc[12] += kv * bflo(v1.z); acc[13] += kv * bfhi(v1.z); acc[14] += kv * bflo(v1.w); acc[15] += kv * bfhi(v1.w);
    }
  }
  float* dst = p.out + (dir == 0 ? OUT_RF : OUT_RB) + ((size_t)(b * 8 + hh) * 64 + dk) * 64 + dvc;
#pragma unroll
  for (int i = 0; i < 4; i++) *(float4*)(dst + 4 * i) = make_float4(acc[4 * i], acc[4 * i + 1], acc[4 * i + 2], acc[4 * i + 3]);
}

DEV void phase_attn0(const Params& p, int bid, int nb, char* smem) {
  for (int it = bid; it < 1280; it += nb) {
    if (it < 256) {
      int b = it >> 6, hq = (it >> 3) & 7, qb = it & 7; int kvh = hq >> 2;
      f32x16 o[2];
      int Tq0 = 4096 + b * 1024 + qb * 128;
      attn_softmax_job<64, false>(p, p.Q1, Tq0, hq * 64, p.KA + kvoff(true, b, kvh, -256, 2, 64, 1280, 256), p.KA, p.VA + kvoff(true, b, kvh, -256, 2, 64, 1280, 256),
                           20, 0, 0, qb * 128, false, 0.f, o, smem);
      store_o64(p, o, Tq0, hq * 64);
    } else if (it < 512) {
      int j = it - 256; int b = j >> 6, hh = (j >> 3) & 7, qb = j & 7;
      ret_job(p, true, b, hh, qb, smem);
    } else if (it < 768) {
      int j = it - 512; int b = j >> 4, hq = (j >> 1) & 7, qb = j & 1; int kvh = hq >> 2;
      f32x16 o[2];
      int Tq0 = b * 256 + qb * 128;
      attn_softmax_job<64, false>(p, p.Q1, Tq0, hq * 64, p.KA + kvoff(false, b, kvh, 0, 2, 64, 1280, 256), p.KA, p.VA + kvoff(false, b, kvh, 0, 2, 64, 1280, 256),
                           4, 0, 0, qb * 128, false, 0.f, o, smem);
      store_o64(p, o, Tq0, hq * 64);
    } else if (it < 1024) {
      int j = it - 768; int b = j >> 4, hh = (j >> 1) & 7, qb = j & 1;
      ret_job(p, false, b, hh, qb, smem);
    } else {
      int j = it - 1024; int b = j >> 4, hh = (j >> 1) & 7, dir = j & 1;
      ret_state_job(p, b, hh, dir, smem);
    }
  }
}
DEV void diff_job(const Params& p, bool smp, int b, int hh, int qb, float lam, char* smem) {
  int lane = threadIdx.x & 63, wave = threadIdx.x >> 6, r = lane & 31, h = lane >> 5;
  int c = wave >> 1;
  int Tq0 = (smp ? 4096 + b * 1024 : b * 256) + qb * 64;
  int nt = smp ? 20 : 4;
  const u16* vb = p.VC + kvoff(smp, b, hh, smp ? -256 : 0, 4, 128, 1280, 256);
  const u16* kb0 = p.KC + kvoff(smp, b, 2 * hh, smp ? -256 : 0, 8, 64, 1280, 256);
  const u16* kb1 = p.KC + kvoff(smp, b, 2 * hh + 1, smp ? -256 : 0, 8, 64, 1280, 256);
  f32x16 o[4];
  attn_softmax_job<128, true>(p, p.Q1, Tq0, (2 * hh + c) * 64, kb0, kb1, vb, nt, 0, 0, 0, false, 0.f, o, smem);
  float* ex = (float*)smem;
  if (wave >= 2) {
#pragma unroll
    for (int ds = 0; ds < 4; ds++)
#pragma unroll
      for (int g = 0; g < 16; g++) ex[(ds * 16 + g) * 128 + (threadIdx.x - 128)] = o[ds][g];
  }
  __syncthreads();
  if (wave < 2) {
    float ss = 0.f;
#pragma unroll
    for (int ds = 0; ds < 4; ds++)
#pragma unroll
      for (int g = 0; g < 16; g++) { float dv = o[ds][g] - lam * ex[(ds * 16 + g) * 128 + threadIdx.x]; o[ds][g] = dv; ss += dv * dv; }
    ss += __shfl_xor(ss, 32);
    float rstd = rsqrtf(ss * (1.f / 128.f) + 1e-6f) * (1.f - LAM_INIT);
    int T = Tq0 + wave * 32 + r;
#pragma unroll
    for (int ds = 0; ds < 4; ds++)
#pragma unroll
      for (int g4 = 0; g4 < 4; g4++) {
        int d0 = ds * 32 + 8 * g4 + 4 * h;
        float4 sg = *(const float4*)(p.subln + d0);
        *(uint2*)(p.MIX + (size_t)T * 1024 + hh * 128 + d0) =
            make_uint2(pack2(o[ds][4 * g4] * rstd * sg.x, o[ds][4 * g4 + 1] * rstd * sg.y),
                       pack2(o[ds][4 * g4 + 2] * rstd * sg.z, o[ds][4 * g4 + 3] * rstd * sg.w));
      }
  }
}
DEV void phase_attn1(const Params& p, int bid, int nb, char* smem) {
  float d1 = 0.f, d2 = 0.f;
  for (int i = 0; i < 64; i++) { d1 += p.lq1[i] * p.lk1[i]; d2 += p.lq2[i] * p.lk2[i]; }
  float lam = __expf(d1) - __expf(d2) + LAM_INIT;
  for (int it = bid; it < 1024; it += nb) {
    if (it < 256) {
      int b = it >> 6, hh = (it >> 4) & 3, qb = it & 15;
      diff_job(p, true, b, hh, qb, lam, smem);
    } else if (it < 512) {
      int j = it - 256; int b = j >> 6, hq = (j >> 3) & 7, qb = j & 7; int kvh = hq >> 2;
      int q0 = qb * 128;
      int lo = (q0 - 128 < 0 ? 0 : q0 - 128) >> 6, hi = (q0 + 256 > 1024 ? 1024 : q0 + 256) >> 6;
      f32x16 o[2];
      int Tq0 = 4096 + b * 1024 + q0;
      attn_softmax_job<64, false>(p, p.Q2, Tq0, hq * 64, p.KD + kvoff(true, b, kvh, -256, 2, 64, 1280, 256), p.KD, p.VD + kvoff(true, b, kvh, -256, 2, 64, 1280, 256),
                           4, lo, hi, q0, true, p.dsink[hq], o, smem);
      store_o64(p, o, Tq0, 512 + hq * 64);
    } else if (it < 768) {
      int j = it - 512; int b = j >> 4, hh = (j >> 2) & 3, qb = j & 3;
      diff_job(p, false, b, hh, qb, lam, smem);
    } else {
      int j = it - 768; int b = j >> 4, hq = (j >> 1) & 7, qb = j & 1; int kvh = hq >> 2;
      f32x16 o[2];
      int Tq0 = b * 256 + qb * 128;
      attn_softmax_job<64, false>(p, p.Q2, Tq0, hq * 64, p.KD + kvoff(false, b, kvh, 0, 2, 64, 1280, 256), p.KD, p.VD + kvoff(false, b, kvh, 0, 2, 64, 1280, 256),
                           4, 0, 0, qb * 128, true, p.dsink[hq], o, smem);
      store_o64(p, o, Tq0, 512 + hq * 64);
    }
  }
}

DEV float ub0(unsigned w) { return (float)(w & 255u); }
DEV float ub1(unsigned w) { return (float)((w >> 8) & 255u); }
DEV float ub2(unsigned w) { return (float)((w >> 16) & 255u); }
DEV float ub3(unsigned w) { return (float)(w >> 24); }
DEV void phase_peer(const Params& p, int layer, int bid, int nb, char* smem) {
  int wave = threadIdx.x >> 6, lane = threadIdx.x & 63;
  float* ws1 = (float*)(smem + wave * 2048); float* ws2 = ws1 + 16;
  int* wi1 = (int*)(ws2 + 16); int* wi2 = wi1 + 16; float* es = (float*)(wi2 + 16); int* eidx = (int*)(es + 16); float* eg = (float*)(eidx + 128);
  const unsigned char* U = p.U8 + (size_t)layer * 16384 * 1024;
  const unsigned char* V = p.V8 + (size_t)layer * 16384 * 1024;
  const float* SU = p.SU + layer * 16384; const float* SV = p.SV + layer * 16384;
  const float* gain = p.norm_ffn + layer * 1024;
  for (int T = bid * 4 + wave; T < 8192; T += nb * 4) {
    const float* sc = p.SC + (size_t)T * 2048;
    for (int hh = 0; hh < 8; hh++) {
      const float* s = sc + hh * 256;
      float a0 = s[lane], a1 = s[lane + 64], b0 = s[128 + lane], b1 = s[192 + lane];
      unsigned ka0 = (fkey(a0) & ~127u) | (unsigned)(127 - lane), ka1 = (fkey(a1) & ~127u) | (unsigned)(63 - lane);
      unsigned kb0 = (fkey(b0) & ~127u) | (unsigned)(127 - lane), kb1 = (fkey(b1) & ~127u) | (unsigned)(63 - lane);
      unsigned pa = 0u, pb = 0u;
      for (int bit = 31; bit >= 0; --bit) {
        unsigned ta = pa | (1u << bit), tb = pb | (1u << bit);
        int ca = __popcll(__ballot(ka0 >= ta)) + __popcll(__ballot(ka1 >= ta));
        int cb = __popcll(__ballot(kb0 >= tb)) + __popcll(__ballot(kb1 >= tb));
        if (ca >= 16) pa = ta;
        if (cb >= 16) pb = tb;
      }
      {
        unsigned long long m0 = __ballot(ka0 >= pa), m1 = __ballot(ka1 >= pa);
        int p0 = mbcnt64(m0), p1 = __popcll(m0) + mbcnt64(m1);
        if (ka0 >= pa) { ws1[p0 & 15] = a0; wi1[p0 & 15] = lane; }
        if (ka1 >= pa) { ws1[p1 & 15] = a1; wi1[p1 & 15] = lane + 64; }
        unsigned long long n0 = __ballot(kb0 >= pb), n1 = __ballot(kb1 >= pb);
        int q0 = mbcnt64(n0), q1 = __popcll(n0) + mbcnt64(n1);
        if (kb0 >= pb) { ws2[q0 & 15] = b0; wi2[q0 & 15] = lane; }
        if (kb1 >= pb) { ws2[q1 & 15] = b1; wi2[q1 & 15] = lane + 64; }
      }
      __builtin_amdgcn_fence(__ATOMIC_ACQ_REL, "wavefront");
      __builtin_amdgcn_wave_barrier();
      int bq = lane & 15, aq = lane >> 4;
      float s2v = ws2[bq];
      float c0 = ws1[aq] + s2v, c1 = ws1[aq + 4] + s2v, c2 = ws1[aq + 8] + s2v, c3 = ws1[aq + 12] + s2v;
      unsigned k0 = (fkey(c0) & ~255u) | (unsigned)(255 - lane), k1 = (fkey(c1) & ~255u) | (unsigned)(191 - lane);
      unsigned k2 = (fkey(c2) & ~255u) | (unsigned)(127 - lane), k3 = (fkey(c3) & ~255u) | (unsigned)(63 - lane);
      unsigned pc = 0u;
      for (int bit = 31; bit >= 0; --bit) {
        unsigned tc = pc | (1u << bit);
        int cc = __popcll(__ballot(k0 >= tc)) + __popcll(__ballot(k1 >= tc)) + __popcll(__ballot(k2 >= tc)) + __popcll(__ballot(k3 >= tc));
        if (cc >= 16) pc = tc;
      }
      {
        unsigned long long m0 = __ballot(k0 >= pc), m1 = __ballot(k1 >= pc), m2 = __ballot(k2 >= pc), m3 = __ballot(k3 >= pc);
        int n0 = __popcll(m0), n1 = n0 + __popcll(m1), n2 = n1 + __popcll(m2);
        int i2b = wi2[bq];
        if (k0 >= pc) { int q = mbcnt64(m0) & 15; es[q] = c0; eidx[hh * 16 + q] = wi1[aq] * 128 + i2b; }
        if (k1 >= pc) { int q = (n0 + mbcnt64(m1)) & 15; es[q] = c1; eidx[hh * 16 + q] = wi1[aq + 4] * 128 + i2b; }
        if (k2 >= pc) { int q = (n1 + mbcnt64(m2)) & 15; es[q] = c2; eidx[hh * 16 + q] = wi1[aq + 8] * 128 + i2b; }
        if (k3 >= pc) { int q = (n2 + mbcnt64(m3)) & 15; es[q] = c3; eidx[hh * 16 + q] = wi1[aq + 12] * 128 + i2b; }
      }
      __builtin_amdgcn_fence(__ATOMIC_ACQ_REL, "wavefront");
      __builtin_amdgcn_wave_barrier();
      float ts = es[lane & 15];
      float mx = row_max16(ts);
      float pe = __expf(ts - mx);
      float sm = row_sum16(pe);
      if (lane < 16) eg[hh * 16 + lane] = pe / sm;
      __builtin_amdgcn_fence(__ATOMIC_ACQ_REL, "wavefront");
      __builtin_amdgcn_wave_barrier();
    }
    int mb = T < 4096 ? 0 : 1 + ((T - 4096) >> 10);
    const float* md = p.MOD + (size_t)(layer * 5 + mb) * 6144;
    float4 xv[4]; float ssx = 0.f;
#pragma unroll
    for (int i = 0; i < 4; i++) { xv[i] = *(const float4*)(p.X + (size_t)T * 1024 + (i * 64 + lane) * 4); ssx += xv[i].x * xv[i].x + xv[i].y * xv[i].y + xv[i].z * xv[i].z + xv[i].w * xv[i].w; }
    ssx = wave_sum(ssx);
    float rstdx = rsqrtf(ssx * (1.f / 1024.f) + 1e-6f);
    float4 hv[4]; float hmax = 0.f;
#pragma unroll
    for (int i = 0; i < 4; i++) {
      int col = (i * 64 + lane) * 4;
      float4 g = *(const float4*)(gain + col), sh = *(const float4*)(md + 3 * 1024 + col), scl = *(const float4*)(md + 4 * 1024 + col);
      hv[i].x = xv[i].x * rstdx * g.x * (1.f + scl.x) + sh.x; hv[i].y = xv[i].y * rstdx * g.y * (1.f + scl.y) + sh.y;
      hv[i].z = xv[i].z * rstdx * g.z * (1.f + scl.z) + sh.z; hv[i].w = xv[i].w * rstdx * g.w * (1.f + scl.w) + sh.w;
      hmax = fmaxf(hmax, fmaxf(fmaxf(fabsf(hv[i].x), fabsf(hv[i].y)), fmaxf(fabsf(hv[i].z), fabsf(hv[i].w))));
    }
    hmax = wave_max_f(hmax);
    float hinv = hmax > 0.f ? 127.f / hmax : 0.f, hscale = hmax * (1.f / 127.f);
    int hq[4];
#pragma unroll
    for (int i = 0; i < 4; i++) {
      unsigned b0 = (unsigned)((int)rintf(hv[i].x * hinv)) & 255u, b1 = (unsigned)((int)rintf(hv[i].y * hinv)) & 255u;
      unsigned b2 = (unsigned)((int)rintf(hv[i].z * hinv)) & 255u, b3 = (unsigned)((int)rintf(hv[i].w * hinv)) & 255u;
      hq[i] = (int)(b0 | (b1 << 8) | (b2 << 16) | (b3 << 24));
    }
    float acc[16];
#pragma unroll
    for (int i = 0; i < 16; i++) acc[i] = 0.f;
    float wsum = 0.f;
    for (int bi = 0; bi < 8; bi++) {
      uint4 uq[16], vq[16];
#pragma unroll
      for (int j = 0; j < 16; j++) {
        int e = __builtin_amdgcn_readfirstlane(eidx[bi * 16 + j]);
        uq[j] = *(const uint4*)(U + (size_t)e * 1024 + lane * 16);
      }
#pragma unroll
      for (int j = 0; j < 16; j++) {
        int e = __builtin_amdgcn_readfirstlane(eidx[bi * 16 + j]);
        vq[j] = *(const uint4*)(V + (size_t)e * 1024 + lane * 16);
      }
      int myE = eidx[bi * 16 + (lane & 15)];
      float mysu = SU[myE], mysv = SV[myE], myg = eg[bi * 16 + (lane & 15)];
      float aval = 0.f;
#pragma unroll
      for (int j = 0; j < 16; j++) {
        int d = __builtin_amdgcn_sdot4(hq[0], (int)uq[j].x, 0, false);
        d = __builtin_amdgcn_sdot4(hq[1], (int)uq[j].y, d, false);
        d = __builtin_amdgcn_sdot4(hq[2], (int)uq[j].z, d, false);
        d = __builtin_amdgcn_sdot4(hq[3], (int)uq[j].w, d, false);
        int D = wave_sum_i(d);
        aval = ((lane & 15) == j) ? (float)D : aval;
      }
      float wv = myg * gelu_tanh(aval * (mysu * hscale)) * mysv;
#pragma unroll
      for (int j = 0; j < 16; j++) {
        float w = rlane(wv, j);
        wsum += w;
        acc[0] += w * ub0(vq[j].x); acc[1] += w * ub1(vq[j].x); acc[2] += w * ub2(vq[j].x); acc[3] += w * ub3(vq[j].x);
        acc[4] += w * ub0(vq[j].y); acc[5] += w * ub1(vq[j].y); acc[6] += w * ub2(vq[j].y); acc[7] += w * ub3(vq[j].y);
        acc[8] += w * ub0(vq[j].z); acc[9] += w * ub1(vq[j].z); acc[10] += w * ub2(vq[j].z); acc[11] += w * ub3(vq[j].z);
        acc[12] += w * ub0(vq[j].w); acc[13] += w * ub1(vq[j].w); acc[14] += w * ub2(vq[j].w); acc[15] += w * ub3(vq[j].w);
      }
    }
    float x2[16]; float ss = 0.f;
#pragma unroll
    for (int i = 0; i < 4; i++) {
      int col = (i * 64 + lane) * 4;
      float4 ga = *(const float4*)(md + 5 * 1024 + col);
      x2[i * 4 + 0] = xv[i].x + ga.x * (acc[i * 4 + 0] - 128.f * wsum); x2[i * 4 + 1] = xv[i].y + ga.y * (acc[i * 4 + 1] - 128.f * wsum);
      x2[i * 4 + 2] = xv[i].z + ga.z * (acc[i * 4 + 2] - 128.f * wsum); x2[i * 4 + 3] = xv[i].w + ga.w * (acc[i * 4 + 3] - 128.f * wsum);
    }
#pragma unroll
    for (int i = 0; i < 16; i++) ss += x2[i] * x2[i];
    ss = wave_sum(ss);
    float rstd = rsqrtf(ss * (1.f / 1024.f) + 1e-6f);
    if (layer == 0) {
      const float* md1 = p.MOD + (size_t)(5 + mb) * 6144;
#pragma unroll
      for (int i = 0; i < 4; i++) {
        int col = (i * 64 + lane) * 4;
        *(float4*)(p.X + (size_t)T * 1024 + col) = make_float4(x2[i * 4], x2[i * 4 + 1], x2[i * 4 + 2], x2[i * 4 + 3]);
        float4 g = *(const float4*)(p.norm_mix + 1024 + col), sh = *(const float4*)(md1 + col), scl = *(const float4*)(md1 + 1024 + col);
        float y0 = x2[i * 4] * rstd * g.x * (1.f + scl.x) + sh.x, y1 = x2[i * 4 + 1] * rstd * g.y * (1.f + scl.y) + sh.y;
        float y2 = x2[i * 4 + 2] * rstd * g.z * (1.f + scl.z) + sh.z, y3 = x2[i * 4 + 3] * rstd * g.w * (1.f + scl.w) + sh.w;
        *(uint2*)(p.H + (size_t)T * 1024 + col) = make_uint2(pack2(y0, y1), pack2(y2, y3));
      }
    } else {
#pragma unroll
      for (int i = 0; i < 4; i++) {
        int col = (i * 64 + lane) * 4;
        float4 g = *(const float4*)(p.norm_final + col);
        *(float4*)(p.out + (size_t)T * 1024 + col) = make_float4(x2[i * 4] * rstd * g.x, x2[i * 4 + 1] * rstd * g.y, x2[i * 4 + 2] * rstd * g.z, x2[i * 4 + 3] * rstd * g.w);
      }
    }
  }
}

#define XB_TMO      128
#define XB_XCNT(j)  (256  + 64 * (j))
#define XB_XSUB(j)  (1280 + 64 * (j))
#define XB_XGEN(j)  (2304 + 64 * (j))
#define XB_TOP      3328
#define XB_TOPGEN   3392
#define XCD_BAR_WORDS 3456
#define XB_SPIN_CAP (1u << 20)
#define LAS __attribute__((address_space(3)))
DEV unsigned xb_ld(unsigned* p)              { return __hip_atomic_load(p, __ATOMIC_RELAXED, __HIP_MEMORY_SCOPE_AGENT); }
DEV unsigned xb_add(unsigned* p, unsigned v) { return __hip_atomic_fetch_add(p, v, __ATOMIC_RELAXED, __HIP_MEMORY_SCOPE_AGENT); }
DEV unsigned xb_xcc_id() { return (unsigned)__builtin_amdgcn_s_getreg((3 << 11) | 20) & 0xFu; }
#define XB_SPIN(cond, bar) do { unsigned _sp = 0; while (cond) { __builtin_amdgcn_s_sleep(1); \
    if ((++_sp & 255u) == 0u) { if (xb_ld(&(bar)[XB_TMO])) break; if (_sp > XB_SPIN_CAP) { atomicAdd(&(bar)[XB_TMO], 1u); break; } } } } while (0)
struct XcdBarrier { unsigned* bar; unsigned x; volatile LAS unsigned* st; };
DEV XcdBarrier xcd_barrier_post(unsigned* bar, volatile LAS unsigned* st) {
  XcdBarrier b; b.bar = bar; b.x = xb_xcc_id(); b.st = st;
  if (threadIdx.x == 0) (void)xb_add(&bar[XB_XCNT(b.x)], 1u);
  return b;
}
DEV void xcd_barrier_complete(unsigned* bar, unsigned x, unsigned& nloc, unsigned& nx) {
  const unsigned G = gridDim.x * gridDim.y * gridDim.z;
  unsigned sum, cnt, mine, sp = 0u;
  for (;;) {
    sum = 0u; cnt = 0u; mine = 0u;
#pragma unroll
    for (unsigned j = 0; j < 16; ++j) { const unsigned c = xb_ld(&bar[XB_XCNT(j)]); sum += c; cnt += (c > 0u) ? 1u : 0u; mine = (j == x) ? c : mine; }
    if (sum == G) break;
    __builtin_amdgcn_s_sleep(1);
    if ((++sp & 255u) == 0u) { if (xb_ld(&bar[XB_TMO])) break; if (sp > XB_SPIN_CAP) { atomicAdd(&bar[XB_TMO], 1u); break; } }
  }
  nloc = mine > 0u ? mine : 1u; nx = cnt > 0u ? cnt : 1u;
}
DEV void xcd_barrier(const XcdBarrier& b) {
  asm volatile("s_waitcnt vmcnt(0)" ::: "memory");
  __syncthreads();
  if (threadIdx.x == 0) {
    unsigned* bar = b.bar;
    __builtin_amdgcn_s_waitcnt(0);
    unsigned nloc = b.st[0], nx = b.st[1];
    if (nloc == 0u) { xcd_barrier_complete(bar, b.x, nloc, nx); b.st[0] = nloc; b.st[1] = nx; }
    const unsigned old = xb_add(&bar[XB_XSUB(b.x)], 1u);
    const unsigned gen = old / nloc;
    if (old + 1u == (gen + 1u) * nloc) {
      __builtin_amdgcn_fence(__ATOMIC_RELEASE, "agent");
      asm volatile("s_waitcnt vmcnt(0)" ::: "memory");
      const unsigned og = xb_add(&bar[XB_TOP], 1u);
      const unsigned tg = og / nx;
      if (og + 1u == (tg + 1u) * nx) xb_add(&bar[XB_TOPGEN], 1u);
      else XB_SPIN(xb_ld(&bar[XB_TOPGEN]) == tg, bar);
      __builtin_amdgcn_fence(__ATOMIC_ACQUIRE, "agent");
      xb_add(&bar[XB_XGEN(b.x)], 1u);
      asm volatile("s_waitcnt vmcnt(0)" ::: "memory");
    } else {
      XB_SPIN(xb_ld(&bar[XB_XGEN(b.x)]) == gen, bar);
      __builtin_amdgcn_fence(__ATOMIC_ACQUIRE, "agent");
      asm volatile("s_waitcnt vmcnt(0)" ::: "memory");
    }
  }
  __syncthreads();
}

constexpr int NPHASE = 16;
DEV void run_phase(const Params& p, int ph, int bid, int nb, char* smem) {
  switch (ph) {
    case 0: phase_prep(p, bid, nb, smem); break;
    case 1: phase_ada(p, 0, p.norm_mix, 0, 1, true, bid, nb); break;
    case 2: gemm_phase(p.H, 1024, p.WT_EVIN, 1024, 1024, 64, 22, bid, nb, smem, [&](int m0, int n0, const float* Cs) { epi_inproj0(p, m0, n0, Cs); }); break;
    case 3: phase_attn0(p, bid, nb, smem); break;
    case 4: gemm_phase(p.MIX, 1024, p.WT_EVOUT, 1024, 1024, 64, 8, bid, nb, smem, [&](int m0, int n0, const float* Cs) { epi_outproj(p, 0, m0, n0, Cs); }); break;
    case 5: phase_ada(p, 0, p.norm_ffn, 3, 4, false, bid, nb); break;
    case 12: phase_ada(p, 1, p.norm_ffn + 1024, 3, 4, false, bid, nb); break;
    case 6: case 13: {
      int layer = ph == 6 ? 0 : 1;
      gemm_phase(p.H, 1024, p.WT_PQ + (size_t)layer * 2048 * 1024, 1024, 1024, 64, 16, bid, nb, smem, [&](int m0, int n0, const float* Cs) {
        int lane = threadIdx.x & 63, wave = threadIdx.x >> 6;
        for (int rr = wave; rr < 128; rr += 4) {
          float2 c = *(const float2*)(Cs + rr * 128 + lane * 2);
          *(unsigned*)(p.PQ + (size_t)(m0 + rr) * 2048 + n0 + lane * 2) = pack2(c.x, c.y);
        }
      });
    } break;
    case 7: case 14: {
      int layer = ph == 7 ? 0 : 1;
      const u16* sk = p.SUBK + (size_t)layer * 16 * 128 * 128;
      for (int it = bid; it < 64 * 16; it += nb) {
        int mt = it >> 4, hc = it & 15;
        f32x16 acc[2][2];
        zero16(acc[0][0]); zero16(acc[0][1]); zero16(acc[1][0]); zero16(acc[1][1]);
        gemm_tile(p.PQ + (size_t)mt * 128 * 2048 + hc * 128, 2048, sk + (size_t)hc * 128 * 128, 128, 128, smem, acc);
        const float* Cs = (const float*)smem;
        int lane = threadIdx.x & 63, wave = threadIdx.x >> 6;
        for (int rr = wave; rr < 128; rr += 4) {
          float2 c = *(const float2*)(Cs + rr * 128 + lane * 2);
          *(float2*)(p.SC + (size_t)(mt * 128 + rr) * 2048 + hc * 128 + lane * 2) = c;
        }
      }
    } break;
    case 8: phase_peer(p, 0, bid, nb, smem); break;
    case 15: phase_peer(p, 1, bid, nb, smem); break;
    case 9: gemm_phase(p.H, 1024, p.WT_ODIN, 1024, 1024, 64, 18, bid, nb, smem, [&](int m0, int n0, const float* Cs) { epi_inproj1(p, m0, n0, Cs); }); break;
    case 10: phase_attn1(p, bid, nb, smem); break;
    case 11: gemm_phase(p.MIX, 1024, p.WT_ODOUT, 1024, 1024, 64, 8, bid, nb, smem, [&](int m0, int n0, const float* Cs) { epi_outproj(p, 1, m0, n0, Cs); }); break;
    default: break;
  }
}

template <int PH> DEV void run_all(const Params& p, cg::grid_group& grid, const XcdBarrier& xb, char* smem) {
  run_phase(p, PH, blockIdx.x, gridDim.x, smem);
  if constexpr (PH + 1 < NPHASE) {
    if constexpr (PH == 0) grid.sync(); else xcd_barrier(xb);
    run_all<PH + 1>(p, grid, xb, smem);
  }
}
__global__ void __launch_bounds__(256, 2) mega_kernel(Params p) {
  __shared__ __attribute__((aligned(16))) char smem[77824];
  __shared__ uint4 xb_words;
  if (threadIdx.x == 0) xb_words = make_uint4(0u, 0u, 0u, 0u);
  __syncthreads();
  XcdBarrier xb = xcd_barrier_post(p.BAR, (volatile LAS unsigned*)&xb_words);
  cg::grid_group grid = cg::this_grid();
  run_all<0>(p, grid, xb, smem);
}
#if MULTI_LAUNCH
template <int PH> __global__ void __launch_bounds__(256, 2) phase_kernel(Params p) {
  __shared__ __attribute__((aligned(16))) char smem[77824];
  run_phase(p, PH, blockIdx.x, gridDim.x, smem);
}
template <int PH> static void launch_all(const Params& p, int grid, hipStream_t s) {
  phase_kernel<PH><<<grid, 256, 0, s>>>(p);
  if constexpr (PH + 1 < NPHASE) launch_all<PH + 1>(p, grid, s);
}
#endif

extern "C" void kernel_launch(void* const* d_in, const int* in_sizes, int n_in, void* d_out, int out_size, void* d_ws, size_t ws_size, hipStream_t stream) {
  Params p{};
  const float* const* in = (const float* const*)d_in;
  p.xp = in[0]; p.xs = in[1]; p.c = in[2]; p.cctx = in[3]; p.cak = in[4]; p.cav = in[5]; p.srf = in[6]; p.srb = in[7];
  p.cck = in[8]; p.ccv = in[9]; p.cdk = in[10]; p.cdv = in[11];
  p.mod_w = in[12]; p.mod_b = in[13]; p.norm_mix = in[14]; p.norm_ffn = in[15]; p.norm_final = in[16];
  p.ev_w_in = in[17]; p.ev_w_out = in[18]; p.a_q_norm = in[19]; p.a_k_norm = in[20]; p.rdf = in[21]; p.rdb = in[22];
  p.od_w_in = in[23]; p.od_w_out = in[24]; p.lq1 = in[25]; p.lk1 = in[26]; p.lq2 = in[27]; p.lk2 = in[28]; p.subln = in[29]; p.dsink = in[30];
  p.peer_wq = in[31]; p.peer_sk = in[32]; p.peer_u = in[33]; p.peer_v = in[34];
  p.out = (float*)d_out;
  char* w = (char*)d_ws; size_t off = 0;
  auto take = [&](size_t bytes) { char* r = w + off; off += (bytes + 255) & ~(size_t)255; return r; };
  p.BAR = (unsigned*)take(XCD_BAR_WORDS * 4);
  p.MOD = (float*)take(61440 * 4);
  p.ROPEC = (float*)take(32768 * 4); p.ROPES = (float*)take(32768 * 4);
  p.X = (float*)take((size_t)8192 * 1024 * 4);
  p.SC = (float*)take((size_t)8192 * 2048 * 4);
  p.WT_EVIN = (u16*)take((size_t)2816 * 1024 * 2); p.WT_EVOUT = (u16*)take((size_t)1024 * 1024 * 2);
  p.WT_ODIN = (u16*)take((size_t)2304 * 1024 * 2); p.WT_ODOUT = (u16*)take((size_t)1024 * 1024 * 2);
  p.WT_PQ = (u16*)take((size_t)2 * 2048 * 1024 * 2); p.SUBK = (u16*)take((size_t)524288 * 2);
  p.U16 = nullptr; p.V16 = nullptr;
  p.U8 = (unsigned char*)take((size_t)2 * 16384 * 1024); p.V8 = (unsigned char*)take((size_t)2 * 16384 * 1024);
  p.SU = (float*)take(32768 * 4); p.SV = (float*)take(32768 * 4);
  p.H = (u16*)take((size_t)8192 * 1024 * 2); p.MIX = (u16*)take((size_t)8192 * 1024 * 2);
  p.Q1 = (u16*)take((size_t)8192 * 512 * 2); p.Q2 = (u16*)take((size_t)8192 * 512 * 2); p.SG = (u16*)take((size_t)8192 * 512 * 2);
  p.KA = (u16*)take((size_t)1179648 * 2); p.VA = (u16*)take((size_t)1179648 * 2);
  p.RK = (u16*)take((size_t)4194304 * 2); p.RV = (u16*)take((size_t)4194304 * 2);
  p.KC = (u16*)take((size_t)4718592 * 2); p.VC = (u16*)take((size_t)4718592 * 2);
  p.KD = (u16*)take((size_t)1179648 * 2); p.VD = (u16*)take((size_t)1179648 * 2);
  p.PQ = (u16*)take((size_t)8192 * 2048 * 2);
  (void)in_sizes; (void)n_in; (void)out_size; (void)ws_size;
#if MULTI_LAUNCH
  launch_all<0>(p, 512, stream);
#else
  static int grid_blocks = 0;
  if (!grid_blocks) {
    int dev = 0, cus = 0, per_cu = 0;
    hipGetDevice(&dev);
    hipDeviceGetAttribute(&cus, hipDeviceAttributeMultiprocessorCount, dev);
    hipOccupancyMaxActiveBlocksPerMultiprocessor(&per_cu, mega_kernel, 256, 0);
    if (per_cu > 2) per_cu = 2;
    if (per_cu < 1) per_cu = 1;
    grid_blocks = cus * per_cu;
  }
  (void)hipMemsetAsync(p.BAR, 0, XCD_BAR_WORDS * 4, stream);
  void* args[] = {&p};
  hipError_t e = hipLaunchCooperativeKernel((void*)mega_kernel, dim3(grid_blocks), dim3(256), args, 0, stream);
  if (e != hipSuccess) fprintf(stderr, "cooperative launch failed: %s (grid %d)\n", hipGetErrorString(e), grid_blocks);
#endif
}
```

Measured before the change: 1.665 ms.

## Remap GEMM tiles per XCD, unroll GEMM k-loop, batch loads, constant workspace offsets

Workspace pointers become compile-time offsets from a single base, which frees kernel-argument SGPRs. The GEMM main loop is unrolled by two with explicit ping-pong buffers, and GEMM and subkey tiles are remapped so that blocks on the same XCD share M tiles for L2 reuse. It also batches loads in the quant and mod prep loops and rewrites the PEER expert loop to software-prefetch U/V rows. These touch many unrelated parts and raise register pressure and the risk of indexing mistakes.

```diff
diff --git a/kernel.hip b/kernel.hip
--- a/kernel.hip
+++ b/kernel.hip
@@ -25,11 +25,37 @@
   const float *od_w_in, *od_w_out, *lq1, *lk1, *lq2, *lk2, *subln, *dsink;
   const float *peer_wq, *peer_sk, *peer_u, *peer_v;
   float* out;
-  float *MOD, *ROPEC, *ROPES, *X, *SC;
-  u16 *WT_EVIN, *WT_EVOUT, *WT_ODIN, *WT_ODOUT, *WT_PQ, *SUBK, *U16, *V16, *H, *MIX, *Q1, *Q2, *SG;
-  u16 *KA, *VA, *RK, *RV, *KC, *VC, *KD, *VD, *PQ;
-  unsigned* BAR;
-  unsigned char *U8, *V8; float *SU, *SV;
+  char* ws;
+  __device__ __forceinline__ unsigned* BAR() const { return (unsigned*)(ws + 0ull); }
+  __device__ __forceinline__ float* MOD() const { return (float*)(ws + 13824ull); }
+  __device__ __forceinline__ float* ROPEC() const { return (float*)(ws + 259584ull); }
+  __device__ __forceinline__ float* ROPES() const { return (float*)(ws + 390656ull); }
+  __device__ __forceinline__ float* X() const { return (float*)(ws + 521728ull); }
+  __device__ __forceinline__ float* SC() const { return (float*)(ws + 34076160ull); }
+  __device__ __forceinline__ u16* WT_EVIN() const { return (u16*)(ws + 101185024ull); }
+  __device__ __forceinline__ u16* WT_EVOUT() const { return (u16*)(ws + 106952192ull); }
+  __device__ __forceinline__ u16* WT_ODIN() const { return (u16*)(ws + 109049344ull); }
+  __device__ __forceinline__ u16* WT_ODOUT() const { return (u16*)(ws + 113767936ull); }
+  __device__ __forceinline__ u16* WT_PQ() const { return (u16*)(ws + 115865088ull); }
+  __device__ __forceinline__ u16* SUBK() const { return (u16*)(ws + 124253696ull); }
+  __device__ __forceinline__ unsigned char* U8() const { return (unsigned char*)(ws + 125302272ull); }
+  __device__ __forceinline__ unsigned char* V8() const { return (unsigned char*)(ws + 158856704ull); }
+  __device__ __forceinline__ float* SU() const { return (float*)(ws + 192411136ull); }
+  __device__ __forceinline__ float* SV() const { return (float*)(ws + 192542208ull); }
+  __device__ __forceinline__ u16* H() const { return (u16*)(ws + 192673280ull); }
+  __device__ __forceinline__ u16* MIX() const { return (u16*)(ws + 209450496ull); }
+  __device__ __forceinline__ u16* Q1() const { return (u16*)(ws + 226227712ull); }
+  __device__ __forceinline__ u16* Q2() const { return (u16*)(ws + 234616320ull); }
+  __device__ __forceinline__ u16* SG() const { return (u16*)(ws + 243004928ull); }
+  __device__ __forceinline__ u16* KA() const { return (u16*)(ws + 251393536ull); }
+  __device__ __forceinline__ u16* VA() const { return (u16*)(ws + 253752832ull); }
+  __device__ __forceinline__ u16* RK() const { return (u16*)(ws + 256112128ull); }
+  __device__ __forceinline__ u16* RV() const { return (u16*)(ws + 264500736ull); }
+  __device__ __forceinline__ u16* KC() const { return (u16*)(ws + 272889344ull); }
+  __device__ __forceinline__ u16* VC() const { return (u16*)(ws + 282326528ull); }
+  __device__ __forceinline__ u16* KD() const { return (u16*)(ws + 291763712ull); }
+  __device__ __forceinline__ u16* VD() const { return (u16*)(ws + 294123008ull); }
+  __device__ __forceinline__ u16* PQ() const { return (u16*)(ws + 296482304ull); }
 };
 
 DEV u16 f2bf(float f) { unsigned u = __float_as_uint(f); u += 0x7fffu + ((u >> 16) & 1u); return (u16)(u >> 16); }
@@ -91,27 +117,29 @@
 DEV int mbcnt64(unsigned long long m) { return (int)__builtin_amdgcn_mbcnt_hi((unsigned)(m >> 32), __builtin_amdgcn_mbcnt_lo((unsigned)m, 0u)); }
 template <bool SGN> DEV void prep_quant(const float* __restrict__ src, unsigned char* __restrict__ dst, float* __restrict__ scale, int row0) {
   int lane = threadIdx.x & 63, wave = threadIdx.x >> 6;
-  for (int rr = wave; rr < 16; rr += 4) {
-    int row = row0 + rr;
-    const float* x = src + (size_t)row * 1024;
-    float4 v[4]; float mx = 0.f;
-#pragma unroll
-    for (int i = 0; i < 4; i++) {
-      v[i] = *(const float4*)(x + (i * 64 + lane) * 4);
-      mx = fmaxf(mx, fmaxf(fmaxf(fabsf(v[i].x), fabsf(v[i].y)), fmaxf(fabsf(v[i].z), fabsf(v[i].w))));
-    }
+  int rbase = row0 + wave * 4;
+  float4 v[4][4];
+#pragma unroll
+  for (int q = 0; q < 4; q++)
+#pragma unroll
+    for (int i = 0; i < 4; i++) v[q][i] = *(const float4*)(src + (size_t)(rbase + q) * 1024 + (i * 64 + lane) * 4);
+#pragma unroll
+  for (int q = 0; q < 4; q++) {
+    float mx = 0.f;
+#pragma unroll
+    for (int i = 0; i < 4; i++) mx = fmaxf(mx, fmaxf(fmaxf(fabsf(v[q][i].x), fabsf(v[q][i].y)), fmaxf(fabsf(v[q][i].z), fabsf(v[q][i].w))));
     mx = wave_max_f(mx);
     float inv = mx > 0.f ? 127.f / mx : 0.f;
     unsigned w[4];
 #pragma unroll
     for (int i = 0; i < 4; i++) {
       int off = SGN ? 0 : 128;
-      unsigned b0 = (unsigned)((int)rintf(v[i].x * inv) + off) & 255u, b1 = (unsigned)((int)rintf(v[i].y * inv) + off) & 255u;
-      unsigned b2 = (unsigned)((int)rintf(v[i].z * inv) + off) & 255u, b3 = (unsigned)((int)rintf(v[i].w * inv) + off) & 255u;
+      unsigned b0 = (unsigned)((int)rintf(v[q][i].x * inv) + off) & 255u, b1 = (unsigned)((int)rintf(v[q][i].y * inv) + off) & 255u;
+      unsigned b2 = (unsigned)((int)rintf(v[q][i].z * inv) + off) & 255u, b3 = (unsigned)((int)rintf(v[q][i].w * inv) + off) & 255u;
       w[i] = b0 | (b1 << 8) | (b2 << 16) | (b3 << 24);
     }
-    *(uint4*)(dst + (size_t)row * 1024 + lane * 16) = make_uint4(w[0], w[1], w[2], w[3]);
-    if (lane == 0) scale[row] = mx * (1.f / 127.f);
+    *(uint4*)(dst + (size_t)(rbase + q) * 1024 + lane * 16) = make_uint4(w[0], w[1], w[2], w[3]);
+    if (lane == 0) scale[rbase + q] = mx * (1.f / 127.f);
   }
 }
 
@@ -155,9 +183,15 @@
   int col = t & 63, kg = t >> 6;
   float a0 = 0, a1 = 0, a2 = 0, a3 = 0, a4 = 0;
   const float* w = p.mod_w + (size_t)l * 1024 * 6144 + n0 + col;
-  for (int k = kg; k < 1024; k += 4) {
-    float wv = w[(size_t)k * 6144];
-    a0 += sc[k] * wv; a1 += sc[1024 + k] * wv; a2 += sc[2048 + k] * wv; a3 += sc[3072 + k] * wv; a4 += sc[4096 + k] * wv;
+  for (int k0 = kg; k0 < 1024; k0 += 32) {
+    float wv[8];
+#pragma unroll
+    for (int u = 0; u < 8; u++) wv[u] = w[(size_t)(k0 + 4 * u) * 6144];
+#pragma unroll
+    for (int u = 0; u < 8; u++) {
+      int k = k0 + 4 * u;
+      a0 += sc[k] * wv[u]; a1 += sc[1024 + k] * wv[u]; a2 += sc[2048 + k] * wv[u]; a3 += sc[3072 + k] * wv[u]; a4 += sc[4096 + k] * wv[u];
+    }
   }
   float* red = sm + 5120;
   red[(kg * 5 + 0) * 64 + col] = a0; red[(kg * 5 + 1) * 64 + col] = a1; red[(kg * 5 + 2) * 64 + col] = a2;
@@ -167,20 +201,20 @@
 #pragma unroll
     for (int b = 0; b < 5; b++) {
       float s = red[(0 * 5 + b) * 64 + t] + red[(1 * 5 + b) * 64 + t] + red[(2 * 5 + b) * 64 + t] + red[(3 * 5 + b) * 64 + t];
-      p.MOD[(size_t)(l * 5 + b) * 6144 + n0 + t] = s + p.mod_b[l * 6144 + n0 + t];
+      p.MOD()[(size_t)(l * 5 + b) * 6144 + n0 + t] = s + p.mod_b[l * 6144 + n0 + t];
     }
   }
   __syncthreads();
 }
 DEV void prep_cache(const Params& p, int it) {
   const float* src; u16* dst;
-  if (it < 8)       { int ch = it;      src = p.cak + (size_t)ch * 16384; dst = p.KA + (size_t)4096 * 2 * 64 + (size_t)ch * 1280 * 64; }
-  else if (it < 16) { int ch = it - 8;  src = p.cav + (size_t)ch * 16384; dst = p.VA + (size_t)4096 * 2 * 64 + (size_t)ch * 1280 * 64; }
-  else if (it < 48) { int ch = it - 16; src = p.cck + (size_t)ch * 16384; dst = p.KC + (size_t)4096 * 8 * 64 + (size_t)ch * 1280 * 64; }
+  if (it < 8)       { int ch = it;      src = p.cak + (size_t)ch * 16384; dst = p.KA() + (size_t)4096 * 2 * 64 + (size_t)ch * 1280 * 64; }
+  else if (it < 16) { int ch = it - 8;  src = p.cav + (size_t)ch * 16384; dst = p.VA() + (size_t)4096 * 2 * 64 + (size_t)ch * 1280 * 64; }
+  else if (it < 48) { int ch = it - 16; src = p.cck + (size_t)ch * 16384; dst = p.KC() + (size_t)4096 * 8 * 64 + (size_t)ch * 1280 * 64; }
   else if (it < 80) { int ch = (it - 48) >> 1, hf = (it - 48) & 1;
-                      src = p.ccv + (size_t)ch * 32768 + hf * 16384; dst = p.VC + (size_t)4096 * 4 * 128 + (size_t)ch * 1280 * 128 + hf * 16384; }
-  else if (it < 88) { int ch = it - 80; src = p.cdk + (size_t)ch * 16384; dst = p.KD + (size_t)4096 * 2 * 64 + (size_t)ch * 1280 * 64; }
-  else              { int ch = it - 88; src = p.cdv + (size_t)ch * 16384; dst = p.VD + (size_t)4096 * 2 * 64 + (size_t)ch * 1280 * 64; }
+                      src = p.ccv + (size_t)ch * 32768 + hf * 16384; dst = p.VC() + (size_t)4096 * 4 * 128 + (size_t)ch * 1280 * 128 + hf * 16384; }
+  else if (it < 88) { int ch = it - 80; src = p.cdk + (size_t)ch * 16384; dst = p.KD() + (size_t)4096 * 2 * 64 + (size_t)ch * 1280 * 64; }
+  else              { int ch = it - 88; src = p.cdv + (size_t)ch * 16384; dst = p.VD() + (size_t)4096 * 2 * 64 + (size_t)ch * 1280 * 64; }
   conv_item(src, dst);
 }
 DEV void prep_rope(const Params& p, int it) {
@@ -190,7 +224,7 @@
     float pos = (a < 16) ? (float)(tpos >> 6) : (float)(tpos & 63);
     float inv = exp2f(-(float)(a & 15) * (13.287712379549449f / 16.f));
     float ang = pos * inv;
-    p.ROPEC[idx] = __cosf(ang); p.ROPES[idx] = __sinf(ang);
+    p.ROPEC()[idx] = __cosf(ang); p.ROPES()[idx] = __sinf(ang);
   }
 }
 constexpr int PREP_T0 = 704, PREP_T1 = PREP_T0 + 256, PREP_T2 = PREP_T1 + 576, PREP_T3 = PREP_T2 + 256, PREP_T4 = PREP_T3 + 1024;
@@ -199,14 +233,14 @@
   float* sm = (float*)smem;
   for (int it0 = bid; it0 < PREP_MOD; it0 += nb) {
     int it = (it0 < 192) ? (PREP_RO + it0) : (it0 - 192);
-    if (it < PREP_T0) prep_transpose(p.ev_w_in, 2816, p.WT_EVIN, it, sm);
-    else if (it < PREP_T1) prep_transpose(p.ev_w_out, 1024, p.WT_EVOUT, it - PREP_T0, sm);
-    else if (it < PREP_T2) prep_transpose(p.od_w_in, 2304, p.WT_ODIN, it - PREP_T1, sm);
-    else if (it < PREP_T3) prep_transpose(p.od_w_out, 1024, p.WT_ODOUT, it - PREP_T2, sm);
-    else if (it < PREP_T4) { int j = it - PREP_T3; int l = j >> 9; prep_transpose(p.peer_wq + (size_t)l * 1024 * 2048, 2048, p.WT_PQ + (size_t)l * 2048 * 1024, j & 511, sm); }
-    else if (it < PREP_U) prep_quant<true>(p.peer_u, p.U8, p.SU, (it - PREP_T4) * 16);
-    else if (it < PREP_V) prep_quant<false>(p.peer_v, p.V8, p.SV, (it - PREP_U) * 16);
-    else if (it < PREP_SK) { size_t o = (size_t)(it - PREP_V) * 16384; conv_item(p.peer_sk + o, p.SUBK + o); }
+    if (it < PREP_T0) prep_transpose(p.ev_w_in, 2816, p.WT_EVIN(), it, sm);
+    else if (it < PREP_T1) prep_transpose(p.ev_w_out, 1024, p.WT_EVOUT(), it - PREP_T0, sm);
+    else if (it < PREP_T2) prep_transpose(p.od_w_in, 2304, p.WT_ODIN(), it - PREP_T1, sm);
+    else if (it < PREP_T3) prep_transpose(p.od_w_out, 1024, p.WT_ODOUT(), it - PREP_T2, sm);
+    else if (it < PREP_T4) { int j = it - PREP_T3; int l = j >> 9; prep_transpose(p.peer_wq + (size_t)l * 1024 * 2048, 2048, p.WT_PQ() + (size_t)l * 2048 * 1024, j & 511, sm); }
+    else if (it < PREP_U) prep_quant<true>(p.peer_u, p.U8(), p.SU(), (it - PREP_T4) * 16);
+    else if (it < PREP_V) prep_quant<false>(p.peer_v, p.V8(), p.SV(), (it - PREP_U) * 16);
+    else if (it < PREP_SK) { size_t o = (size_t)(it - PREP_V) * 16384; conv_item(p.peer_sk + o, p.SUBK() + o); }
     else if (it < PREP_CA) prep_cache(p, it - PREP_SK);
     else if (it < PREP_RO) prep_rope(p, it - PREP_CA);
     else prep_mod(p, it - PREP_RO, sm);
@@ -216,9 +250,9 @@
 DEV void phase_ada(const Params& p, int layer, const float* __restrict__ gain, int shift_i, int scale_i, bool from_input, int bid, int nb) {
   int wave = threadIdx.x >> 6, lane = threadIdx.x & 63;
   for (int T = bid * 4 + wave; T < 8192; T += nb * 4) {
-    const float* xr = from_input ? (T < 4096 ? p.xp + (size_t)T * 1024 : p.xs + (size_t)(T - 4096) * 1024) : p.X + (size_t)T * 1024;
+    const float* xr = from_input ? (T < 4096 ? p.xp + (size_t)T * 1024 : p.xs + (size_t)(T - 4096) * 1024) : p.X() + (size_t)T * 1024;
     int mb = T < 4096 ? 0 : 1 + ((T - 4096) >> 10);
-    const float* md = p.MOD + (size_t)(layer * 5 + mb) * 6144;
+    const float* md = p.MOD() + (size_t)(layer * 5 + mb) * 6144;
     float4 v[4]; float ss = 0;
 #pragma unroll
     for (int i = 0; i < 4; i++) { v[i] = *(const float4*)(xr + (i * 64 + lane) * 4); ss += v[i].x * v[i].x + v[i].y * v[i].y + v[i].z * v[i].z + v[i].w * v[i].w; }
@@ -230,7 +264,7 @@
       float4 g = *(const float4*)(gain + col), sh = *(const float4*)(md + shift_i * 1024 + col), sc = *(const float4*)(md + scale_i * 1024 + col);
       float y0 = v[i].x * rstd * g.x * (1.f + sc.x) + sh.x, y1 = v[i].y * rstd * g.y * (1.f + sc.y) + sh.y;
       float y2 = v[i].z * rstd * g.z * (1.f + sc.z) + sh.z, y3 = v[i].w * rstd * g.w * (1.f + sc.w) + sh.w;
-      *(uint2*)(p.H + (size_t)T * 1024 + col) = make_uint2(pack2(y0, y1), pack2(y2, y3));
+      *(uint2*)(p.H() + (size_t)T * 1024 + col) = make_uint2(pack2(y0, y1), pack2(y2, y3));
     }
   }
 }
@@ -254,27 +288,34 @@
   u32x4 ra0, ra1, ra2, ra3, rb0, rb1, rb2, rb3;
   u32x4 na0, na1, na2, na3, nb0, nb1, nb2, nb3;
   int nk = K >> 6;
+#define GSTORE8N(BUF) { u16* wa_ = (u16*)(smem + (BUF) * 36864) + lrow * 72 + lkc; u16* wb_ = wa_ + 128 * 72; \
+  *(u32x4*)(wa_) = na0; *(u32x4*)(wa_ + 32 * 72) = na1; *(u32x4*)(wa_ + 64 * 72) = na2; *(u32x4*)(wa_ + 96 * 72) = na3; \
+  *(u32x4*)(wb_) = nb0; *(u32x4*)(wb_ + 32 * 72) = nb1; *(u32x4*)(wb_ + 64 * 72) = nb2; *(u32x4*)(wb_ + 96 * 72) = nb3; }
+#define GCOMPUTE(BUF) { const u16* sA = (const u16*)(smem + (BUF) * 36864); const u16* sB = sA + 128 * 72; \
+    _Pragma("unroll") for (int kk = 0; kk < 4; kk++) { \
+      bf16x8 a0 = *(const bf16x8*)(sA + (wm * 64 + r) * 72 + kk * 16 + h * 8); \
+      bf16x8 a1 = *(const bf16x8*)(sA + (wm * 64 + 32 + r) * 72 + kk * 16 + h * 8); \
+      bf16x8 b0 = *(const bf16x8*)(sB + (wn * 64 + r) * 72 + kk * 16 + h * 8); \
+      bf16x8 b1 = *(const bf16x8*)(sB + (wn * 64 + 32 + r) * 72 + kk * 16 + h * 8); \
+      acc[0][0] = mfma32(a0, b0, acc[0][0]); acc[0][1] = mfma32(a0, b1, acc[0][1]); \
+      acc[1][0] = mfma32(a1, b0, acc[1][0]); acc[1][1] = mfma32(a1, b1, acc[1][1]); } }
   GLOAD8(ap, bp)
   __syncthreads();
   GSTORE8(0)
   if (nk > 1) { GLOAD8(ap + 64, bp + 64) }
   na0 = ra0; na1 = ra1; na2 = ra2; na3 = ra3; nb0 = rb0; nb1 = rb1; nb2 = rb2; nb3 = rb3;
   __syncthreads();
-  for (int kt = 0; kt < nk; kt++) {
+  for (int kt = 0; kt < nk; kt += 2) {
     if (kt + 2 < nk) { GLOAD8N(ap + (kt + 2) * 64, bp + (kt + 2) * 64) }
-    const u16* sA = (const u16*)(smem + (kt & 1) * 36864); const u16* sB = sA + 128 * 72;
-#pragma unroll
-    for (int kk = 0; kk < 4; kk++) {
-      bf16x8 a0 = *(const bf16x8*)(sA + (wm * 64 + r) * 72 + kk * 16 + h * 8);
-      bf16x8 a1 = *(const bf16x8*)(sA + (wm * 64 + 32 + r) * 72 + kk * 16 + h * 8);
-      bf16x8 b0 = *(const bf16x8*)(sB + (wn * 64 + r) * 72 + kk * 16 + h * 8);
-      bf16x8 b1 = *(const bf16x8*)(sB + (wn * 64 + 32 + r) * 72 + kk * 16 + h * 8);
-      acc[0][0] = mfma32(a0, b0, acc[0][0]); acc[0][1] = mfma32(a0, b1, acc[0][1]);
-      acc[1][0] = mfma32(a1, b0, acc[1][0]); acc[1][1] = mfma32(a1, b1, acc[1][1]);
-    }
-    if (kt + 1 < nk) { GSTORE8((kt + 1) & 1) }
+    GCOMPUTE(0)
+    if (kt + 1 < nk) { GSTORE8(1) }
     __syncthreads();
-    ra0 = na0; ra1 = na1; ra2 = na2; ra3 = na3; rb0 = nb0; rb1 = nb1; rb2 = nb2; rb3 = nb3;
+    if (kt + 1 < nk) {
+      if (kt + 3 < nk) { GLOAD8(ap + (kt + 3) * 64, bp + (kt + 3) * 64) }
+      GCOMPUTE(1)
+      if (kt + 2 < nk) { GSTORE8N(0) }
+      __syncthreads();
+    }
   }
   __syncthreads();
   float* Cs = (float*)smem;
@@ -288,14 +329,28 @@
   __syncthreads();
 }
 
+DEV bool xcd_tile(int li, int bid, int NTl, int& mt, int& nt) {
+  if (li >= 8 * NTl) return false;
+  mt = 8 * (bid & 7) + (li & 7); nt = li >> 3; return true;
+}
 template <class Epi>
 DEV void gemm_phase(const u16* A, int lda, const u16* Bt, int ldb, int K, int MT, int NTl, int bid, int nb, char* smem, Epi epi) {
-  for (int it = bid; it < MT * NTl; it += nb) {
-    int mt = it / NTl, nt = it % NTl;
-    f32x16 acc[2][2];
-    zero16(acc[0][0]); zero16(acc[0][1]); zero16(acc[1][0]); zero16(acc[1][1]);
-    gemm_tile(A + (size_t)mt * 128 * lda, lda, Bt + (size_t)nt * 128 * ldb, ldb, K, smem, acc);
-    epi(mt * 128, nt * 128, (const float*)smem);
+  if ((nb & 7) == 0 && MT == 64) {
+    int mt, nt;
+    for (int li = bid >> 3; xcd_tile(li, bid, NTl, mt, nt); li += nb >> 3) {
+      f32x16 acc[2][2];
+      zero16(acc[0][0]); zero16(acc[0][1]); zero16(acc[1][0]); zero16(acc[1][1]);
+      gemm_tile(A + (size_t)mt * 128 * lda, lda, Bt + (size_t)nt * 128 * ldb, ldb, K, smem, acc);
+      epi(mt * 128, nt * 128, (const float*)smem);
+    }
+  } else {
+    for (int it = bid; it < MT * NTl; it += nb) {
+      int mt = it / NTl, nt = it % NTl;
+      f32x16 acc[2][2];
+      zero16(acc[0][0]); zero16(acc[0][1]); zero16(acc[1][0]); zero16(acc[1][1]);
+      gemm_tile(A + (size_t)mt * 128 * lda, lda, Bt + (size_t)nt * 128 * ldb, ldb, K, smem, acc);
+      epi(mt * 128, nt * 128, (const float*)smem);
+    }
   }
 }
 
@@ -306,93 +361,127 @@
 DEV void rope_pair(const Params& p, float& x, float& y, int tpos, int d) {
   float px = __shfl_xor(x, 16), py = __shfl_xor(y, 16);
   int a = d & 31;
-  float c0 = p.ROPEC[tpos * 32 + a], c1 = p.ROPEC[tpos * 32 + a + 1];
-  float s0 = p.ROPES[tpos * 32 + a], s1 = p.ROPES[tpos * 32 + a + 1];
+  float c0 = p.ROPEC()[tpos * 32 + a], c1 = p.ROPEC()[tpos * 32 + a + 1];
+  float s0 = p.ROPES()[tpos * 32 + a], s1 = p.ROPES()[tpos * 32 + a + 1];
   if (d < 32) { x = x * c0 - px * s0; y = y * c1 - py * s1; }
   else        { x = px * s0 + x * c0; y = py * s1 + y * c1; }
 }
 
-DEV void epi_inproj0(const Params& p, int m0, int n0, const float* Cs) {
+DEV void rope_apply(float& x, float& y, float4 cs, int d) {
+  float px = __shfl_xor(x, 16), py = __shfl_xor(y, 16);
+  if (d < 32) { x = x * cs.x - px * cs.z; y = y * cs.y - py * cs.w; }
+  else        { x = px * cs.z + x * cs.x; y = py * cs.w + y * cs.y; }
+}
+DEV float4 rope_cs(const Params& p, int tpos, int d) {
+  int a = d & 31;
+  float2 c = *(const float2*)(p.ROPEC() + tpos * 32 + a), s = *(const float2*)(p.ROPES() + tpos * 32 + a);
+  return make_float4(c.x, c.y, s.x, s.y);
+}
+template <int SEG, bool SMP>
+DEV void epi0_rows(const Params& p, int m0, int n0, const float* Cs) {
   int lane = threadIdx.x & 63, wave = threadIdx.x >> 6;
-  for (int rr = wave; rr < 128; rr += 4) {
-    int T = m0 + rr; bool smp; int b, tpos; tok_decode(T, smp, b, tpos);
+  int col = n0 + lane * 2; int d = col & 63;
+  float g0 = 1.f, g1 = 1.f;
+  if (SEG == 0) { g0 = p.a_q_norm[d]; g1 = p.a_q_norm[d + 1]; }
+  if (SEG == 1) { g0 = p.a_k_norm[d]; g1 = p.a_k_norm[d + 1]; }
+  int segbase = SEG == 0 ? 0 : SEG == 1 ? 512 : SEG == 2 ? 640 : SEG == 3 ? 768 : SEG == 4 ? 1280 : SEG == 5 ? 1792 : 2304;
+  int hh = (col - segbase) >> 6;
+#pragma unroll 4
+  for (int i = 0; i < 32; i++) {
+    int rr = wave + 4 * i;
+    int T = m0 + rr;
+    int b = SMP ? (T - 4096) >> 10 : T >> 8;
+    int tpos = SMP ? (T - 4096) & 1023 : T & 255;
     float2 c = *(const float2*)(Cs + rr * 128 + lane * 2);
-    int col = n0 + lane * 2; int d = col & 63;
-    if (n0 < 640) {
+    if (SEG <= 1) {
+      float4 cs = make_float4(1.f, 1.f, 0.f, 0.f);
+      if (SMP) cs = rope_cs(p, tpos, d);
       float ss = half_sum32(c.x * c.x + c.y * c.y);
       float rstd = rsqrtf(ss * (1.f / 64.f) + 1e-6f);
-      const float* g = (n0 < 512) ? p.a_q_norm : p.a_k_norm;
-      c.x *= rstd * g[d]; c.y *= rstd * g[d + 1];
-      if (smp) rope_pair(p, c.x, c.y, tpos, d);
-      if (n0 < 512) {
-        *(unsigned*)(p.Q1 + (size_t)T * 512 + col) = pack2(c.x * 0.125f, c.y * 0.125f);
-      } else {
-        int hh = (col - 512) >> 6;
-        *(unsigned*)(p.KA + kvoff(smp, b, hh, tpos, 2, 64, 1280, 256) + d) = pack2(c.x, c.y);
-        if (!smp) *(float2*)(p.out + OUT_AK + ((size_t)(b * 2 + hh) * 256 + tpos) * 64 + d) = c;
-      }
-    } else if (n0 < 768) {
-      int hh = (col - 640) >> 6;
-      *(unsigned*)(p.VA + kvoff(smp, b, hh, tpos, 2, 64, 1280, 256) + d) = pack2(c.x, c.y);
-      if (!smp) *(float2*)(p.out + OUT_AV + ((size_t)(b * 2 + hh) * 256 + tpos) * 64 + d) = c;
-    } else if (n0 < 1280) {
-      *(unsigned*)(p.Q2 + (size_t)T * 512 + (col - 768)) = pack2(c.x, c.y);
-    } else if (n0 < 1792) {
-      int hh = (col - 1280) >> 6;
-      *(unsigned*)(p.RK + kvoff(smp, b, hh, tpos, 8, 64, 1024, 0) + d) = pack2(c.x * 0.125f, c.y * 0.125f);
-    } else if (n0 < 2304) {
-      int hh = (col - 1792) >> 6;
-      *(unsigned*)(p.RV + kvoff(smp, b, hh, tpos, 8, 64, 1024, 0) + d) = pack2(c.x, c.y);
-    } else {
-      *(unsigned*)(p.SG + (size_t)T * 512 + (col - 2304)) = pack2(silu_f(c.x), silu_f(c.y));
-    }
-  }
+      c.x *= rstd * g0; c.y *= rstd * g1;
+      if (SMP) rope_apply(c.x, c.y, cs, d);
+    }
+    if (SEG == 0) *(unsigned*)(p.Q1() + (size_t)T * 512 + col) = pack2(c.x * 0.125f, c.y * 0.125f);
+    if (SEG == 1) {
+      *(unsigned*)(p.KA() + kvoff(SMP, b, hh, tpos, 2, 64, 1280, 256) + d) = pack2(c.x, c.y);
+      if (!SMP) *(float2*)(p.out + OUT_AK + ((size_t)(b * 2 + hh) * 256 + tpos) * 64 + d) = c;
+    }
+    if (SEG == 2) {
+      *(unsigned*)(p.VA() + kvoff(SMP, b, hh, tpos, 2, 64, 1280, 256) + d) = pack2(c.x, c.y);
+      if (!SMP) *(float2*)(p.out + OUT_AV + ((size_t)(b * 2 + hh) * 256 + tpos) * 64 + d) = c;
+    }
+    if (SEG == 3) *(unsigned*)(p.Q2() + (size_t)T * 512 + (col - 768)) = pack2(c.x, c.y);
+    if (SEG == 4) *(unsigned*)(p.RK() + kvoff(SMP, b, hh, tpos, 8, 64, 1024, 0) + d) = pack2(c.x * 0.125f, c.y * 0.125f);
+    if (SEG == 5) *(unsigned*)(p.RV() + kvoff(SMP, b, hh, tpos, 8, 64, 1024, 0) + d) = pack2(c.x, c.y);
+    if (SEG == 6) *(unsigned*)(p.SG() + (size_t)T * 512 + (col - 2304)) = pack2(silu_f(c.x), silu_f(c.y));
+  }
+}
+template <bool SMP> DEV void epi0_disp(const Params& p, int m0, int n0, const float* Cs) {
+  if (n0 < 512) epi0_rows<0, SMP>(p, m0, n0, Cs);
+  else if (n0 < 640) epi0_rows<1, SMP>(p, m0, n0, Cs);
+  else if (n0 < 768) epi0_rows<2, SMP>(p, m0, n0, Cs);
+  else if (n0 < 1280) epi0_rows<3, SMP>(p, m0, n0, Cs);
+  else if (n0 < 1792) epi0_rows<4, SMP>(p, m0, n0, Cs);
+  else if (n0 < 2304) epi0_rows<5, SMP>(p, m0, n0, Cs);
+  else epi0_rows<6, SMP>(p, m0, n0, Cs);
+}
+DEV void epi_inproj0(const Params& p, int m0, int n0, const float* Cs) {
+  if (m0 >= 4096) epi0_disp<true>(p, m0, n0, Cs); else epi0_disp<false>(p, m0, n0, Cs);
+}
+template <int SEG, bool SMP>
+DEV void epi1_rows(const Params& p, int m0, int n0, const float* Cs) {
+  int lane = threadIdx.x & 63, wave = threadIdx.x >> 6;
+  int col = n0 + lane * 2; int d = col & 63;
+  int segbase = SEG == 0 ? 0 : SEG == 1 ? 512 : SEG == 2 ? 1024 : SEG == 3 ? 1536 : SEG == 4 ? 2048 : 2176;
+  int hh = (SEG == 2) ? (col - segbase) >> 7 : (col - segbase) >> 6;
+  int dd = (col - 1024) & 127;
+  constexpr bool ROPE = SMP && (SEG == 0 || SEG == 1 || SEG == 3 || SEG == 4);
+#pragma unroll 4
+  for (int i = 0; i < 32; i++) {
+    int rr = wave + 4 * i;
+    int T = m0 + rr;
+    int b = SMP ? (T - 4096) >> 10 : T >> 8;
+    int tpos = SMP ? (T - 4096) & 1023 : T & 255;
+    float2 c = *(const float2*)(Cs + rr * 128 + lane * 2);
+    if (!SMP) {
+      if (SEG == 1) *(float2*)(p.out + OUT_CK + ((size_t)(b * 8 + hh) * 256 + tpos) * 64 + d) = c;
+      if (SEG == 2) *(float2*)(p.out + OUT_CV + ((size_t)(b * 4 + hh) * 256 + tpos) * 128 + dd) = c;
+      if (SEG == 4) *(float2*)(p.out + OUT_DK + ((size_t)(b * 2 + hh) * 256 + tpos) * 64 + d) = c;
+      if (SEG == 5) *(float2*)(p.out + OUT_DV + ((size_t)(b * 2 + hh) * 256 + tpos) * 64 + d) = c;
+    }
+    if (ROPE) { float4 cs = rope_cs(p, tpos, d); rope_apply(c.x, c.y, cs, d); }
+    if (SEG == 0) *(unsigned*)(p.Q1() + (size_t)T * 512 + col) = pack2(c.x * 0.125f, c.y * 0.125f);
+    if (SEG == 1) *(unsigned*)(p.KC() + kvoff(SMP, b, hh, tpos, 8, 64, 1280, 256) + d) = pack2(c.x, c.y);
+    if (SEG == 2) *(unsigned*)(p.VC() + kvoff(SMP, b, hh, tpos, 4, 128, 1280, 256) + dd) = pack2(c.x, c.y);
+    if (SEG == 3) *(unsigned*)(p.Q2() + (size_t)T * 512 + (col - 1536)) = pack2(c.x * 0.125f, c.y * 0.125f);
+    if (SEG == 4) *(unsigned*)(p.KD() + kvoff(SMP, b, hh, tpos, 2, 64, 1280, 256) + d) = pack2(c.x, c.y);
+    if (SEG == 5) *(unsigned*)(p.VD() + kvoff(SMP, b, hh, tpos, 2, 64, 1280, 256) + d) = pack2(c.x, c.y);
+  }
+}
+template <bool SMP> DEV void epi1_disp(const Params& p, int m0, int n0, const float* Cs) {
+  if (n0 < 512) epi1_rows<0, SMP>(p, m0, n0, Cs);
+  else if (n0 < 1024) epi1_rows<1, SMP>(p, m0, n0, Cs);
+  else if (n0 < 1536) epi1_rows<2, SMP>(p, m0, n0, Cs);
+  else if (n0 < 2048) epi1_rows<3, SMP>(p, m0, n0, Cs);
+  else if (n0 < 2176) epi1_rows<4, SMP>(p, m0, n0, Cs);
+  else epi1_rows<5, SMP>(p, m0, n0, Cs);
 }
 DEV void epi_inproj1(const Params& p, int m0, int n0, const float* Cs) {
-  int lane = threadIdx.x & 63, wave = threadIdx.x >> 6;
-  for (int rr = wave; rr < 128; rr += 4) {
-    int T = m0 + rr; bool smp; int b, tpos; tok_decode(T, smp, b, tpos);
-    float2 c = *(const float2*)(Cs + rr * 128 + lane * 2);
-    int col = n0 + lane * 2; int d = col & 63;
-    if (n0 < 512) {
-      if (smp) rope_pair(p, c.x, c.y, tpos, d);
-      *(unsigned*)(p.Q1 + (size_t)T * 512 + col) = pack2(c.x * 0.125f, c.y * 0.125f);
-    } else if (n0 < 1024) {
-      int mp = (col - 512) >> 6;
-      if (!smp) *(float2*)(p.out + OUT_CK + ((size_t)(b * 8 + mp) * 256 + tpos) * 64 + d) = c;
-      if (smp) rope_pair(p, c.x, c.y, tpos, d);
-      *(unsigned*)(p.KC + kvoff(smp, b, mp, tpos, 8, 64, 1280, 256) + d) = pack2(c.x, c.y);
-    } else if (n0 < 1536) {
-      int hh = (col - 1024) >> 7; int dd = (col - 1024) & 127;
-      if (!smp) *(float2*)(p.out + OUT_CV + ((size_t)(b * 4 + hh) * 256 + tpos) * 128 + dd) = c;
-      *(unsigned*)(p.VC + kvoff(smp, b, hh, tpos, 4, 128, 1280, 256) + dd) = pack2(c.x, c.y);
-    } else if (n0 < 2048) {
-      if (smp) rope_pair(p, c.x, c.y, tpos, d);
-      *(unsigned*)(p.Q2 + (size_t)T * 512 + (col - 1536)) = pack2(c.x * 0.125f, c.y * 0.125f);
-    } else if (n0 < 2176) {
-      int hh = (col - 2048) >> 6;
-      if (!smp) *(float2*)(p.out + OUT_DK + ((size_t)(b * 2 + hh) * 256 + tpos) * 64 + d) = c;
-      if (smp) rope_pair(p, c.x, c.y, tpos, d);
-      *(unsigned*)(p.KD + kvoff(smp, b, hh, tpos, 2, 64, 1280, 256) + d) = pack2(c.x, c.y);
-    } else {
-      int hh = (col - 2176) >> 6;
-      if (!smp) *(float2*)(p.out + OUT_DV + ((size_t)(b * 2 + hh) * 256 + tpos) * 64 + d) = c;
-      *(unsigned*)(p.VD + kvoff(smp, b, hh, tpos, 2, 64, 1280, 256) + d) = pack2(c.x, c.y);
-    }
-  }
+  if (m0 >= 4096) epi1_disp<true>(p, m0, n0, Cs); else epi1_disp<false>(p, m0, n0, Cs);
 }
 DEV void epi_outproj(const Params& p, int layer, int m0, int n0, const float* Cs) {
   int lane = threadIdx.x & 63, wave = threadIdx.x >> 6;
-  for (int rr = wave; rr < 128; rr += 4) {
-    int T = m0 + rr;
-    int mb = T < 4096 ? 0 : 1 + ((T - 4096) >> 10);
-    const float* xr = (layer == 0) ? (T < 4096 ? p.xp + (size_t)T * 1024 : p.xs + (size_t)(T - 4096) * 1024) : p.X + (size_t)T * 1024;
+  int mb = m0 < 4096 ? 0 : 1 + ((m0 - 4096) >> 10);
+  int col = n0 + lane * 2;
+  float2 g = *(const float2*)(p.MOD() + (size_t)(layer * 5 + mb) * 6144 + 2048 + col);
+  const float* xbase = (layer == 0) ? (m0 < 4096 ? p.xp + (size_t)m0 * 1024 : p.xs + (size_t)(m0 - 4096) * 1024) : p.X() + (size_t)m0 * 1024;
+#pragma unroll 8
+  for (int i = 0; i < 32; i++) {
+    int rr = wave + 4 * i;
     float2 c = *(const float2*)(Cs + rr * 128 + lane * 2);
-    int col = n0 + lane * 2;
-    float2 x = *(const float2*)(xr + col);
-    float2 g = *(const float2*)(p.MOD + (size_t)(layer * 5 + mb) * 6144 + 2048 + col);
+    float2 x = *(const float2*)(xbase + (size_t)rr * 1024 + col);
     x.x += g.x * c.x; x.y += g.y * c.y;
-    *(float2*)(p.X + (size_t)T * 1024 + col) = x;
+    *(float2*)(p.X() + (size_t)(m0 + rr) * 1024 + col) = x;
   }
 }
 
@@ -536,23 +625,22 @@
 DEV void attn_loop(int n, PF&& ptrs, const bf16x8 (&qf)[4], f32x16 (&o)[DV / 32], char* smem, XF&& xf, XF1&& xf1) {
   int wave = threadIdx.x >> 6;
   int kofs = (TWOK && wave >= 2) ? 64 * 72 : 0;
-  TileRegs R, Rn;
+  TileRegs R;
   const u16 *kp, *kp2, *vp;
   ptrs(0, kp, kp2, vp); R = tile_load<DV, TWOK>(kp, kp2, vp);
   __syncthreads();
   tile_store<DV, TWOK>(R, smem);
   if (n > 1) { ptrs(1, kp, kp2, vp); R = tile_load<DV, TWOK>(kp, kp2, vp); }
-  Rn = R;
-  __syncthreads();
-  constexpr bool DEEP = (DV == 64);
+  __syncthreads();
+  const u16* b0k = (const u16*)smem + kofs; const u16* b0v = (const u16*)smem + 2 * 64 * 72;
+  const u16* b1k = (const u16*)(smem + ATT_BUF) + kofs; const u16* b1v = (const u16*)(smem + ATT_BUF) + 2 * 64 * 72;
   for (int ti = 0; ti < n; ti++) {
-    if (DEEP) { if (ti + 2 < n) { ptrs(ti + 2, kp, kp2, vp); Rn = tile_load<DV, TWOK>(kp, kp2, vp); } }
-    char* buf = smem + (ti & 1) * ATT_BUF;
-    if constexpr (DV == 128) attn_compute_sub<DV>(qf, o, (const u16*)buf + kofs, (const u16*)buf + 2 * 64 * 72, [&](int sub, f32x16& st) { xf1(ti, sub, st); });
-    else attn_compute<DV>(qf, o, (const u16*)buf + kofs, (const u16*)buf + 2 * 64 * 72, [&](f32x16 (&st)[2]) { xf(ti, st); });
+    const u16* bk = (ti & 1) ? b1k : b0k; const u16* bv = (ti & 1) ? b1v : b0v;
+    if constexpr (DV == 128) attn_compute_sub<DV>(qf, o, bk, bv, [&](int sub, f32x16& st) { xf1(ti, sub, st); });
+    else attn_compute<DV>(qf, o, bk, bv, [&](f32x16 (&st)[2]) { xf(ti, st); });
     if (ti + 1 < n) tile_store<DV, TWOK>(R, smem + ((ti + 1) & 1) * ATT_BUF);
-    if (DEEP) { __syncthreads(); R = Rn; }
-    else { if (ti + 2 < n) { ptrs(ti + 2, kp, kp2, vp); R = tile_load<DV, TWOK>(kp, kp2, vp); } __syncthreads(); }
+    if (ti + 2 < n) { ptrs(ti + 2, kp, kp2, vp); R = tile_load<DV, TWOK>(kp, kp2, vp); }
+    __syncthreads();
   }
 }
 template <int DV>
@@ -629,7 +717,7 @@
 #pragma unroll
     for (int g4 = 0; g4 < 4; g4++) {
       int d0 = ds * 32 + 8 * g4 + 4 * h;
-      *(uint2*)(p.MIX + (size_t)T * 1024 + mixcol + d0) =
+      *(uint2*)(p.MIX() + (size_t)T * 1024 + mixcol + d0) =
           make_uint2(pack2(o[ds][4 * g4], o[ds][4 * g4 + 1]), pack2(o[ds][4 * g4 + 2], o[ds][4 * g4 + 3]));
     }
 }
@@ -639,14 +727,14 @@
   int lane = threadIdx.x & 63, wave = threadIdx.x >> 6, r = lane & 31, h = lane >> 5;
   int L = smp ? 1024 : 256;
   int Tq0 = (smp ? 4096 + b * 1024 : b * 256) + qb * 128;
-  const u16* kb = p.RK + kvoff(smp, b, hh, 0, 8, 64, 1024, 0);
-  const u16* vb = p.RV + kvoff(smp, b, hh, 0, 8, 64, 1024, 0);
+  const u16* kb = p.RK() + kvoff(smp, b, hh, 0, 8, 64, 1024, 0);
+  const u16* vb = p.RV() + kvoff(smp, b, hh, 0, 8, 64, 1024, 0);
   float xf = p.rdf[hh], xb = p.rdb[hh];
   float lf2 = -log1pf(__expf(-xf)) * 1.4426950408889634f;
   float lb2 = -log1pf(__expf(-xb)) * 1.4426950408889634f;
   bf16x8 qf[4];
 #pragma unroll
-  for (int kk = 0; kk < 4; kk++) qf[kk] = *(const bf16x8*)(p.Q2 + (size_t)(Tq0 + wave * 32 + r) * 512 + hh * 64 + kk * 16 + h * 8);
+  for (int kk = 0; kk < 4; kk++) qf[kk] = *(const bf16x8*)(p.Q2() + (size_t)(Tq0 + wave * 32 + r) * 512 + hh * 64 + kk * 16 + h * 8);
   f32x16 o[2]; zero16(o[0]); zero16(o[1]);
   int qpos = qb * 128 + wave * 32 + r;
   int nt = L / 64;
@@ -702,17 +790,17 @@
 #pragma unroll
     for (int g4 = 0; g4 < 4; g4++) {
       int d0 = ds * 32 + 8 * g4 + 4 * h;
-      uint2 gt = *(const uint2*)(p.SG + (size_t)T * 512 + hh * 64 + d0);
+      uint2 gt = *(const uint2*)(p.SG() + (size_t)T * 512 + hh * 64 + d0);
       float y0 = (o[ds][4 * g4] - mean) * rstd * bflo(gt.x), y1 = (o[ds][4 * g4 + 1] - mean) * rstd * bfhi(gt.x);
       float y2 = (o[ds][4 * g4 + 2] - mean) * rstd * bflo(gt.y), y3 = (o[ds][4 * g4 + 3] - mean) * rstd * bfhi(gt.y);
-      *(uint2*)(p.MIX + (size_t)T * 1024 + 512 + hh * 64 + d0) = make_uint2(pack2(y0, y1), pack2(y2, y3));
+      *(uint2*)(p.MIX() + (size_t)T * 1024 + 512 + hh * 64 + d0) = make_uint2(pack2(y0, y1), pack2(y2, y3));
     }
 }
 DEV void ret_state_job(const Params& p, int b, int hh, int dir, char* smem) {
   u16* sKk = (u16*)smem; u16* sVv = sKk + 64 * 64;
   int t = threadIdx.x;
-  const u16* kb = p.RK + kvoff(false, b, hh, 0, 8, 64, 1024, 0);
-  const u16* vb = p.RV + kvoff(false, b, hh, 0, 8, 64, 1024, 0);
+  const u16* kb = p.RK() + kvoff(false, b, hh, 0, 8, 64, 1024, 0);
+  const u16* vb = p.RV() + kvoff(false, b, hh, 0, 8, 64, 1024, 0);
   float xx = dir == 0 ? p.rdf[hh] : p.rdb[hh];
   float lg2 = -log1pf(__expf(-xx)) * 1.4426950408889634f;
   int dk = t >> 2, dvc = (t & 3) * 16;
@@ -751,7 +839,7 @@
       int b = it >> 6, hq = (it >> 3) & 7, qb = it & 7; int kvh = hq >> 2;
       f32x16 o[2];
       int Tq0 = 4096 + b * 1024 + qb * 128;
-      attn_softmax_job<64, false>(p, p.Q1, Tq0, hq * 64, p.KA + kvoff(true, b, kvh, -256, 2, 64, 1280, 256), p.KA, p.VA + kvoff(true, b, kvh, -256, 2, 64, 1280, 256),
+      attn_softmax_job<64, false>(p, p.Q1(), Tq0, hq * 64, p.KA() + kvoff(true, b, kvh, -256, 2, 64, 1280, 256), p.KA(), p.VA() + kvoff(true, b, kvh, -256, 2, 64, 1280, 256),
                            20, 0, 0, qb * 128, false, 0.f, o, smem);
       store_o64(p, o, Tq0, hq * 64);
     } else if (it < 512) {
@@ -761,7 +849,7 @@
       int j = it - 512; int b = j >> 4, hq = (j >> 1) & 7, qb = j & 1; int kvh = hq >> 2;
       f32x16 o[2];
       int Tq0 = b * 256 + qb * 128;
-      attn_softmax_job<64, false>(p, p.Q1, Tq0, hq * 64, p.KA + kvoff(false, b, kvh, 0, 2, 64, 1280, 256), p.KA, p.VA + kvoff(false, b, kvh, 0, 2, 64, 1280, 256),
+      attn_softmax_job<64, false>(p, p.Q1(), Tq0, hq * 64, p.KA() + kvoff(false, b, kvh, 0, 2, 64, 1280, 256), p.KA(), p.VA() + kvoff(false, b, kvh, 0, 2, 64, 1280, 256),
                            4, 0, 0, qb * 128, false, 0.f, o, smem);
       store_o64(p, o, Tq0, hq * 64);
     } else if (it < 1024) {
@@ -778,11 +866,11 @@
   int c = wave >> 1;
   int Tq0 = (smp ? 4096 + b * 1024 : b * 256) + qb * 64;
   int nt = smp ? 20 : 4;
-  const u16* vb = p.VC + kvoff(smp, b, hh, smp ? -256 : 0, 4, 128, 1280, 256);
-  const u16* kb0 = p.KC + kvoff(smp, b, 2 * hh, smp ? -256 : 0, 8, 64, 1280, 256);
-  const u16* kb1 = p.KC + kvoff(smp, b, 2 * hh + 1, smp ? -256 : 0, 8, 64, 1280, 256);
+  const u16* vb = p.VC() + kvoff(smp, b, hh, smp ? -256 : 0, 4, 128, 1280, 256);
+  const u16* kb0 = p.KC() + kvoff(smp, b, 2 * hh, smp ? -256 : 0, 8, 64, 1280, 256);
+  const u16* kb1 = p.KC() + kvoff(smp, b, 2 * hh + 1, smp ? -256 : 0, 8, 64, 1280, 256);
   f32x16 o[4];
-  attn_softmax_job<128, true>(p, p.Q1, Tq0, (2 * hh + c) * 64, kb0, kb1, vb, nt, 0, 0, 0, false, 0.f, o, smem);
+  attn_softmax_job<128, true>(p, p.Q1(), Tq0, (2 * hh + c) * 64, kb0, kb1, vb, nt, 0, 0, 0, false, 0.f, o, smem);
   float* ex = (float*)smem;
   if (wave >= 2) {
 #pragma unroll
@@ -806,7 +894,7 @@
       for (int g4 = 0; g4 < 4; g4++) {
         int d0 = ds * 32 + 8 * g4 + 4 * h;
         float4 sg = *(const float4*)(p.subln + d0);
-        *(uint2*)(p.MIX + (size_t)T * 1024 + hh * 128 + d0) =
+        *(uint2*)(p.MIX() + (size_t)T * 1024 + hh * 128 + d0) =
             make_uint2(pack2(o[ds][4 * g4] * rstd * sg.x, o[ds][4 * g4 + 1] * rstd * sg.y),
                        pack2(o[ds][4 * g4 + 2] * rstd * sg.z, o[ds][4 * g4 + 3] * rstd * sg.w));
       }
@@ -826,7 +914,7 @@
       int lo = (q0 - 128 < 0 ? 0 : q0 - 128) >> 6, hi = (q0 + 256 > 1024 ? 1024 : q0 + 256) >> 6;
       f32x16 o[2];
       int Tq0 = 4096 + b * 1024 + q0;
-      attn_softmax_job<64, false>(p, p.Q2, Tq0, hq * 64, p.KD + kvoff(true, b, kvh, -256, 2, 64, 1280, 256), p.KD, p.VD + kvoff(true, b, kvh, -256, 2, 64, 1280, 256),
+      attn_softmax_job<64, false>(p, p.Q2(), Tq0, hq * 64, p.KD() + kvoff(true, b, kvh, -256, 2, 64, 1280, 256), p.KD(), p.VD() + kvoff(true, b, kvh, -256, 2, 64, 1280, 256),
                            4, lo, hi, q0, true, p.dsink[hq], o, smem);
       store_o64(p, o, Tq0, 512 + hq * 64);
     } else if (it < 768) {
@@ -836,7 +924,7 @@
       int j = it - 768; int b = j >> 4, hq = (j >> 1) & 7, qb = j & 1; int kvh = hq >> 2;
       f32x16 o[2];
       int Tq0 = b * 256 + qb * 128;
-      attn_softmax_job<64, false>(p, p.Q2, Tq0, hq * 64, p.KD + kvoff(false, b, kvh, 0, 2, 64, 1280, 256), p.KD, p.VD + kvoff(false, b, kvh, 0, 2, 64, 1280, 256),
+      attn_softmax_job<64, false>(p, p.Q2(), Tq0, hq * 64, p.KD() + kvoff(false, b, kvh, 0, 2, 64, 1280, 256), p.KD(), p.VD() + kvoff(false, b, kvh, 0, 2, 64, 1280, 256),
                            4, 0, 0, qb * 128, true, p.dsink[hq], o, smem);
       store_o64(p, o, Tq0, 512 + hq * 64);
     }
@@ -851,12 +939,12 @@
   int wave = threadIdx.x >> 6, lane = threadIdx.x & 63;
   float* ws1 = (float*)(smem + wave * 2048); float* ws2 = ws1 + 16;
   int* wi1 = (int*)(ws2 + 16); int* wi2 = wi1 + 16; float* es = (float*)(wi2 + 16); int* eidx = (int*)(es + 16); float* eg = (float*)(eidx + 128);
-  const unsigned char* U = p.U8 + (size_t)layer * 16384 * 1024;
-  const unsigned char* V = p.V8 + (size_t)layer * 16384 * 1024;
-  const float* SU = p.SU + layer * 16384; const float* SV = p.SV + layer * 16384;
+  const unsigned char* U = p.U8() + (size_t)layer * 16384 * 1024;
+  const unsigned char* V = p.V8() + (size_t)layer * 16384 * 1024;
+  const float* SU = p.SU() + layer * 16384; const float* SV = p.SV() + layer * 16384;
   const float* gain = p.norm_ffn + layer * 1024;
   for (int T = bid * 4 + wave; T < 8192; T += nb * 4) {
-    const float* sc = p.SC + (size_t)T * 2048;
+    const float* sc = p.SC() + (size_t)T * 2048;
     for (int hh = 0; hh < 8; hh++) {
       const float* s = sc + hh * 256;
       float a0 = s[lane], a1 = s[lane + 64], b0 = s[128 + lane], b1 = s[192 + lane];
@@ -913,10 +1001,10 @@
       __builtin_amdgcn_wave_barrier();
     }
     int mb = T < 4096 ? 0 : 1 + ((T - 4096) >> 10);
-    const float* md = p.MOD + (size_t)(layer * 5 + mb) * 6144;
+    const float* md = p.MOD() + (size_t)(layer * 5 + mb) * 6144;
     float4 xv[4]; float ssx = 0.f;
 #pragma unroll
-    for (int i = 0; i < 4; i++) { xv[i] = *(const float4*)(p.X + (size_t)T * 1024 + (i * 64 + lane) * 4); ssx += xv[i].x * xv[i].x + xv[i].y * xv[i].y + xv[i].z * xv[i].z + xv[i].w * xv[i].w; }
+    for (int i = 0; i < 4; i++) { xv[i] = *(const float4*)(p.X() + (size_t)T * 1024 + (i * 64 + lane) * 4); ssx += xv[i].x * xv[i].x + xv[i].y * xv[i].y + xv[i].z * xv[i].z + xv[i].w * xv[i].w; }
     ssx = wave_sum(ssx);
     float rstdx = rsqrtf(ssx * (1.f / 1024.f) + 1e-6f);
     float4 hv[4]; float hmax = 0.f;
@@ -937,44 +1025,42 @@
       unsigned b2 = (unsigned)((int)rintf(hv[i].z * hinv)) & 255u, b3 = (unsigned)((int)rintf(hv[i].w * hinv)) & 255u;
       hq[i] = (int)(b0 | (b1 << 8) | (b2 << 16) | (b3 << 24));
     }
+#define PLOAD8(SET, TBL, B0) _Pragma("unroll") for (int j = 0; j < 8; j++) { \
+        int e_ = __builtin_amdgcn_readfirstlane(eidx[(B0) * 8 + j]); SET[j] = *(const u32x4*)(TBL + (size_t)e_ * 1024 + lane * 16); }
+#define PDOT8(SET, B0) _Pragma("unroll") for (int j = 0; j < 8; j++) { \
+        int d_ = __builtin_amdgcn_sdot4(hq[0], (int)SET[j][0], 0, false); d_ = __builtin_amdgcn_sdot4(hq[1], (int)SET[j][1], d_, false); \
+        d_ = __builtin_amdgcn_sdot4(hq[2], (int)SET[j][2], d_, false); d_ = __builtin_amdgcn_sdot4(hq[3], (int)SET[j][3], d_, false); \
+        float D_ = (float)wave_sum_i(d_); int e_ = (B0) * 8 + j; bool me_ = lane == (e_ & 63); \
+        a0 = (me_ && e_ < 64) ? D_ : a0; a1 = (me_ && e_ >= 64) ? D_ : a1; }
+#define PACC8(SET, B0) _Pragma("unroll") for (int j = 0; j < 8; j++) { \
+        int e_ = (B0) * 8 + j; float w = rlane(e_ < 64 ? w0 : w1, e_ & 63); \
+        acc[0] += w * ub0(SET[j][0]); acc[1] += w * ub1(SET[j][0]); acc[2] += w * ub2(SET[j][0]); acc[3] += w * ub3(SET[j][0]); \
+        acc[4] += w * ub0(SET[j][1]); acc[5] += w * ub1(SET[j][1]); acc[6] += w * ub2(SET[j][1]); acc[7] += w * ub3(SET[j][1]); \
+        acc[8] += w * ub0(SET[j][2]); acc[9] += w * ub1(SET[j][2]); acc[10] += w * ub2(SET[j][2]); acc[11] += w * ub3(SET[j][2]); \
+        acc[12] += w * ub0(SET[j][3]); acc[13] += w * ub1(SET[j][3]); acc[14] += w * ub2(SET[j][3]); acc[15] += w * ub3(SET[j][3]); }
     float acc[16];
 #pragma unroll
     for (int i = 0; i < 16; i++) acc[i] = 0.f;
-    float wsum = 0.f;
-    for (int bi = 0; bi < 8; bi++) {
-      uint4 uq[16], vq[16];
-#pragma unroll
-      for (int j = 0; j < 16; j++) {
-        int e = __builtin_amdgcn_readfirstlane(eidx[bi * 16 + j]);
-        uq[j] = *(const uint4*)(U + (size_t)e * 1024 + lane * 16);
-      }
-#pragma unroll
-      for (int j = 0; j < 16; j++) {
-        int e = __builtin_amdgcn_readfirstlane(eidx[bi * 16 + j]);
-        vq[j] = *(const uint4*)(V + (size_t)e * 1024 + lane * 16);
-      }
-      int myE = eidx[bi * 16 + (lane & 15)];
-      float mysu = SU[myE], mysv = SV[myE], myg = eg[bi * 16 + (lane & 15)];
-      float aval = 0.f;
-#pragma unroll
-      for (int j = 0; j < 16; j++) {
-        int d = __builtin_amdgcn_sdot4(hq[0], (int)uq[j].x, 0, false);
-        d = __builtin_amdgcn_sdot4(hq[1], (int)uq[j].y, d, false);
-        d = __builtin_amdgcn_sdot4(hq[2], (int)uq[j].z, d, false);
-        d = __builtin_amdgcn_sdot4(hq[3], (int)uq[j].w, d, false);
-        int D = wave_sum_i(d);
-        aval = ((lane & 15) == j) ? (float)D : aval;
-      }
-      float wv = myg * gelu_tanh(aval * (mysu * hscale)) * mysv;
-#pragma unroll
-      for (int j = 0; j < 16; j++) {
-        float w = rlane(wv, j);
-        wsum += w;
-        acc[0] += w * ub0(vq[j].x); acc[1] += w * ub1(vq[j].x); acc[2] += w * ub2(vq[j].x); acc[3] += w * ub3(vq[j].x);
-        acc[4] += w * ub0(vq[j].y); acc[5] += w * ub1(vq[j].y); acc[6] += w * ub2(vq[j].y); acc[7] += w * ub3(vq[j].y);
-        acc[8] += w * ub0(vq[j].z); acc[9] += w * ub1(vq[j].z); acc[10] += w * ub2(vq[j].z); acc[11] += w * ub3(vq[j].z);
-        acc[12] += w * ub0(vq[j].w); acc[13] += w * ub1(vq[j].w); acc[14] += w * ub2(vq[j].w); acc[15] += w * ub3(vq[j].w);
-      }
+    float a0 = 0.f, a1 = 0.f;
+    u32x4 sa[8], sb[8];
+    PLOAD8(sa, U, 0)
+#pragma unroll 1
+    for (int bi = 0; bi < 16; bi += 2) {
+      PLOAD8(sb, U, bi + 1)
+      PDOT8(sa, bi)
+      if (bi + 2 < 16) { PLOAD8(sa, U, bi + 2) } else { PLOAD8(sa, V, 0) }
+      PDOT8(sb, bi + 1)
+    }
+    int e0 = eidx[lane], e1 = eidx[lane + 64];
+    float w0 = eg[lane] * gelu_tanh(a0 * (SU[e0] * hscale)) * SV[e0];
+    float w1 = eg[lane + 64] * gelu_tanh(a1 * (SU[e1] * hscale)) * SV[e1];
+    float wsum = wave_sum(w0 + w1);
+#pragma unroll 1
+    for (int bi = 0; bi < 16; bi += 2) {
+      PLOAD8(sb, V, bi + 1)
+      PACC8(sa, bi)
+      if (bi + 2 < 16) { PLOAD8(sa, V, bi + 2) }
+      PACC8(sb, bi + 1)
     }
     float x2[16]; float ss = 0.f;
 #pragma unroll
@@ -989,15 +1075,15 @@
     ss = wave_sum(ss);
     float rstd = rsqrtf(ss * (1.f / 1024.f) + 1e-6f);
     if (layer == 0) {
-      const float* md1 = p.MOD + (size_t)(5 + mb) * 6144;
+      const float* md1 = p.MOD() + (size_t)(5 + mb) * 6144;
 #pragma unroll
       for (int i = 0; i < 4; i++) {
         int col = (i * 64 + lane) * 4;
-        *(float4*)(p.X + (size_t)T * 1024 + col) = make_float4(x2[i * 4], x2[i * 4 + 1], x2[i * 4 + 2], x2[i * 4 + 3]);
+        *(float4*)(p.X() + (size_t)T * 1024 + col) = make_float4(x2[i * 4], x2[i * 4 + 1], x2[i * 4 + 2], x2[i * 4 + 3]);
         float4 g = *(const float4*)(p.norm_mix + 1024 + col), sh = *(const float4*)(md1 + col), scl = *(const float4*)(md1 + 1024 + col);
         float y0 = x2[i * 4] * rstd * g.x * (1.f + scl.x) + sh.x, y1 = x2[i * 4 + 1] * rstd * g.y * (1.f + scl.y) + sh.y;
         float y2 = x2[i * 4 + 2] * rstd * g.z * (1.f + scl.z) + sh.z, y3 = x2[i * 4 + 3] * rstd * g.w * (1.f + scl.w) + sh.w;
-        *(uint2*)(p.H + (size_t)T * 1024 + col) = make_uint2(pack2(y0, y1), pack2(y2, y3));
+        *(uint2*)(p.H() + (size_t)T * 1024 + col) = make_uint2(pack2(y0, y1), pack2(y2, y3));
       }
     } else {
 #pragma unroll
@@ -1077,42 +1163,45 @@
   switch (ph) {
     case 0: phase_prep(p, bid, nb, smem); break;
     case 1: phase_ada(p, 0, p.norm_mix, 0, 1, true, bid, nb); break;
-    case 2: gemm_phase(p.H, 1024, p.WT_EVIN, 1024, 1024, 64, 22, bid, nb, smem, [&](int m0, int n0, const float* Cs) { epi_inproj0(p, m0, n0, Cs); }); break;
+    case 2: gemm_phase(p.H(), 1024, p.WT_EVIN(), 1024, 1024, 64, 22, bid, nb, smem, [&](int m0, int n0, const float* Cs) { epi_inproj0(p, m0, n0, Cs); }); break;
     case 3: phase_attn0(p, bid, nb, smem); break;
-    case 4: gemm_phase(p.MIX, 1024, p.WT_EVOUT, 1024, 1024, 64, 8, bid, nb, smem, [&](int m0, int n0, const float* Cs) { epi_outproj(p, 0, m0, n0, Cs); }); break;
+    case 4: gemm_phase(p.MIX(), 1024, p.WT_EVOUT(), 1024, 1024, 64, 8, bid, nb, smem, [&](int m0, int n0, const float* Cs) { epi_outproj(p, 0, m0, n0, Cs); }); break;
     case 5: phase_ada(p, 0, p.norm_ffn, 3, 4, false, bid, nb); break;
     case 12: phase_ada(p, 1, p.norm_ffn + 1024, 3, 4, false, bid, nb); break;
     case 6: case 13: {
       int layer = ph == 6 ? 0 : 1;
-      gemm_phase(p.H, 1024, p.WT_PQ + (size_t)layer * 2048 * 1024, 1024, 1024, 64, 16, bid, nb, smem, [&](int m0, int n0, const float* Cs) {
+      gemm_phase(p.H(), 1024, p.WT_PQ() + (size_t)layer * 2048 * 1024, 1024, 1024, 64, 16, bid, nb, smem, [&](int m0, int n0, const float* Cs) {
         int lane = threadIdx.x & 63, wave = threadIdx.x >> 6;
+#pragma unroll 8
         for (int rr = wave; rr < 128; rr += 4) {
           float2 c = *(const float2*)(Cs + rr * 128 + lane * 2);
-          *(unsigned*)(p.PQ + (size_t)(m0 + rr) * 2048 + n0 + lane * 2) = pack2(c.x, c.y);
+          *(unsigned*)(p.PQ() + (size_t)(m0 + rr) * 2048 + n0 + lane * 2) = pack2(c.x, c.y);
         }
       });
     } break;
     case 7: case 14: {
       int layer = ph == 7 ? 0 : 1;
-      const u16* sk = p.SUBK + (size_t)layer * 16 * 128 * 128;
+      const u16* sk = p.SUBK() + (size_t)layer * 16 * 128 * 128;
       for (int it = bid; it < 64 * 16; it += nb) {
-        int mt = it >> 4, hc = it & 15;
+        int mt, hc;
+        if ((nb & 7) == 0) { int li = (it - (bid & 7)) >> 3; mt = 8 * (bid & 7) + (li & 7); hc = (li >> 3) & 15; } else { mt = it >> 4; hc = it & 15; }
         f32x16 acc[2][2];
         zero16(acc[0][0]); zero16(acc[0][1]); zero16(acc[1][0]); zero16(acc[1][1]);
-        gemm_tile(p.PQ + (size_t)mt * 128 * 2048 + hc * 128, 2048, sk + (size_t)hc * 128 * 128, 128, 128, smem, acc);
+        gemm_tile(p.PQ() + (size_t)mt * 128 * 2048 + hc * 128, 2048, sk + (size_t)hc * 128 * 128, 128, 128, smem, acc);
         const float* Cs = (const float*)smem;
         int lane = threadIdx.x & 63, wave = threadIdx.x >> 6;
+#pragma unroll 8
         for (int rr = wave; rr < 128; rr += 4) {
           float2 c = *(const float2*)(Cs + rr * 128 + lane * 2);
-          *(float2*)(p.SC + (size_t)(mt * 128 + rr) * 2048 + hc * 128 + lane * 2) = c;
+          *(float2*)(p.SC() + (size_t)(mt * 128 + rr) * 2048 + hc * 128 + lane * 2) = c;
         }
       }
     } break;
     case 8: phase_peer(p, 0, bid, nb, smem); break;
     case 15: phase_peer(p, 1, bid, nb, smem); break;
-    case 9: gemm_phase(p.H, 1024, p.WT_ODIN, 1024, 1024, 64, 18, bid, nb, smem, [&](int m0, int n0, const float* Cs) { epi_inproj1(p, m0, n0, Cs); }); break;
+    case 9: gemm_phase(p.H(), 1024, p.WT_ODIN(), 1024, 1024, 64, 18, bid, nb, smem, [&](int m0, int n0, const float* Cs) { epi_inproj1(p, m0, n0, Cs); }); break;
     case 10: phase_attn1(p, bid, nb, smem); break;
-    case 11: gemm_phase(p.MIX, 1024, p.WT_ODOUT, 1024, 1024, 64, 8, bid, nb, smem, [&](int m0, int n0, const float* Cs) { epi_outproj(p, 1, m0, n0, Cs); }); break;
+    case 11: gemm_phase(p.MIX(), 1024, p.WT_ODOUT(), 1024, 1024, 64, 8, bid, nb, smem, [&](int m0, int n0, const float* Cs) { epi_outproj(p, 1, m0, n0, Cs); }); break;
     default: break;
   }
 }
@@ -1129,7 +1218,7 @@
   __shared__ uint4 xb_words;
   if (threadIdx.x == 0) xb_words = make_uint4(0u, 0u, 0u, 0u);
   __syncthreads();
-  XcdBarrier xb = xcd_barrier_post(p.BAR, (volatile LAS unsigned*)&xb_words);
+  XcdBarrier xb = xcd_barrier_post(p.BAR(), (volatile LAS unsigned*)&xb_words);
   cg::grid_group grid = cg::this_grid();
   run_all<0>(p, grid, xb, smem);
 }
@@ -1154,26 +1243,7 @@
   p.od_w_in = in[23]; p.od_w_out = in[24]; p.lq1 = in[25]; p.lk1 = in[26]; p.lq2 = in[27]; p.lk2 = in[28]; p.subln = in[29]; p.dsink = in[30];
   p.peer_wq = in[31]; p.peer_sk = in[32]; p.peer_u = in[33]; p.peer_v = in[34];
   p.out = (float*)d_out;
-  char* w = (char*)d_ws; size_t off = 0;
-  auto take = [&](size_t bytes) { char* r = w + off; off += (bytes + 255) & ~(size_t)255; return r; };
-  p.BAR = (unsigned*)take(XCD_BAR_WORDS * 4);
-  p.MOD = (float*)take(61440 * 4);
-  p.ROPEC = (float*)take(32768 * 4); p.ROPES = (float*)take(32768 * 4);
-  p.X = (float*)take((size_t)8192 * 1024 * 4);
-  p.SC = (float*)take((size_t)8192 * 2048 * 4);
-  p.WT_EVIN = (u16*)take((size_t)2816 * 1024 * 2); p.WT_EVOUT = (u16*)take((size_t)1024 * 1024 * 2);
-  p.WT_ODIN = (u16*)take((size_t)2304 * 1024 * 2); p.WT_ODOUT = (u16*)take((size_t)1024 * 1024 * 2);
-  p.WT_PQ = (u16*)take((size_t)2 * 2048 * 1024 * 2); p.SUBK = (u16*)take((size_t)524288 * 2);
-  p.U16 = nullptr; p.V16 = nullptr;
-  p.U8 = (unsigned char*)take((size_t)2 * 16384 * 1024); p.V8 = (unsigned char*)take((size_t)2 * 16384 * 1024);
-  p.SU = (float*)take(32768 * 4); p.SV = (float*)take(32768 * 4);
-  p.H = (u16*)take((size_t)8192 * 1024 * 2); p.MIX = (u16*)take((size_t)8192 * 1024 * 2);
-  p.Q1 = (u16*)take((size_t)8192 * 512 * 2); p.Q2 = (u16*)take((size_t)8192 * 512 * 2); p.SG = (u16*)take((size_t)8192 * 512 * 2);
-  p.KA = (u16*)take((size_t)1179648 * 2); p.VA = (u16*)take((size_t)1179648 * 2);
-  p.RK = (u16*)take((size_t)4194304 * 2); p.RV = (u16*)take((size_t)4194304 * 2);
-  p.KC = (u16*)take((size_t)4718592 * 2); p.VC = (u16*)take((size_t)4718592 * 2);
-  p.KD = (u16*)take((size_t)1179648 * 2); p.VD = (u16*)take((size_t)1179648 * 2);
-  p.PQ = (u16*)take((size_t)8192 * 2048 * 2);
+  p.ws = (char*)d_ws;
   (void)in_sizes; (void)n_in; (void)out_size; (void)ws_size;
 #if MULTI_LAUNCH
   launch_all<0>(p, 512, stream);
@@ -1188,7 +1258,7 @@
     if (per_cu < 1) per_cu = 1;
     grid_blocks = cus * per_cu;
   }
-  (void)hipMemsetAsync(p.BAR, 0, XCD_BAR_WORDS * 4, stream);
+  (void)hipMemsetAsync(d_ws, 0, XCD_BAR_WORDS * 4, stream);
   void* args[] = {&p};
   hipError_t e = hipLaunchCooperativeKernel((void*)mega_kernel, dim3(grid_blocks), dim3(256), args, 0, stream);
   if (e != hipSuccess) fprintf(stderr, "cooperative launch failed: %s (grid %d)\n", hipGetErrorString(e), grid_blocks);
```

New measurement: 1.516 ms. -8.9%, faster.
